# Kernel optimization log

Measured on AMD Instinct MI355X. Metric: run time of the kernel, lower is better.

Reference implementation:

```python
"""Hybrid decoder trunk: 4 layers of a macaron block whose token-mixing sub-layer runs
parallel head groups (Hymba-style): differential attention heads (Diff-Transformer) and
multi-scale causal pooling channel groups (PoolFormer-style), sharing one combined input
projection and one output projection.

Input  x: (BATCH, SEQ, D_MODEL) float32
Output   : (BATCH, SEQ, D_MODEL) float32
"""
import math
import jax, jax.numpy as jnp
from jax import lax

D_MODEL = 1024
BATCH = 1
SEQ = 16384
DEPTH = 4

MIX_WIDTH = D_MODEL
ATTN_WIDTH = MIX_WIDTH // 2
POOL_WIDTH = MIX_WIDTH - ATTN_WIDTH
DIFF_HEAD_DIM = 64
N_DIFF_HEADS = ATTN_WIDTH // (2 * DIFF_HEAD_DIM)
N_POOL_GROUPS = 4
POOL_GROUP_WIDTH = POOL_WIDTH // N_POOL_GROUPS
POOL_WINDOWS = (2, 4, 8, 16)
D_FF = ((8 * D_MODEL // 3 + 255) // 256) * 256
IN_WIDTH = 3 * ATTN_WIDTH + POOL_WIDTH
ROPE_THETA = 10000.0
Q_BLOCK = 128
NORM_EPS = 1e-6


def rms_norm(x, g):
    xf = x.astype(jnp.float32)
    y = xf * lax.rsqrt(jnp.mean(xf * xf, axis=-1, keepdims=True) + NORM_EPS)
    return (y * g.astype(jnp.float32)).astype(x.dtype)


def swiglu(h, w_gate, w_up, w_down):
    return (jax.nn.silu(h @ w_gate) * (h @ w_up)) @ w_down


def rope_tables(seq, dim):
    inv_freq = ROPE_THETA ** (-jnp.arange(0, dim, 2, dtype=jnp.float32) / dim)
    ang = jnp.arange(seq, dtype=jnp.float32)[:, None] * inv_freq[None, :]
    ang = jnp.concatenate([ang, ang], axis=-1)
    return jnp.cos(ang), jnp.sin(ang)


def apply_rope(t, cos, sin):
    half = t.shape[-1] // 2
    t1, t2 = t[..., :half], t[..., half:]
    rot = jnp.concatenate([-t2, t1], axis=-1)
    c = cos[None, :, None, None, :]
    s = sin[None, :, None, None, :]
    return (t.astype(jnp.float32) * c + rot.astype(jnp.float32) * s).astype(t.dtype)


def diff_attention(q, k, v, lam):
    """Causal differential attention swept over 128-query blocks.
    q, k: (B, S, H, 2, d) (maps 1 and 2), v: (B, S, H, 2d), lam: scalar.
    Returns (B, S, H, 2d) = (softmax(Q1K1^T) - lam * softmax(Q2K2^T)) V."""
    B, S, H, _, d = q.shape
    nb = S // Q_BLOCK
    scale = d ** -0.5
    kt = jnp.transpose(k, (0, 2, 3, 1, 4))
    vt = jnp.transpose(v, (0, 2, 1, 3))
    qb = (q * scale).reshape(B, nb, Q_BLOCK, H, 2, d).transpose(1, 0, 3, 4, 2, 5)
    key_pos = jnp.arange(S, dtype=jnp.int32)
    starts = jnp.arange(nb, dtype=jnp.int32) * Q_BLOCK

    def block(args):
        q_blk, start = args
        s = jnp.einsum('bhcqd,bhckd->bhcqk', q_blk, kt).astype(jnp.float32)
        q_pos = start + jnp.arange(Q_BLOCK, dtype=jnp.int32)
        mask = key_pos[None, :] <= q_pos[:, None]
        s = jnp.where(mask, s, -jnp.inf)
        p = jax.nn.softmax(s, axis=-1)
        a = p[:, :, 0] - lam * p[:, :, 1]
        return jnp.einsum('bhqk,bhke->bhqe', a.astype(v.dtype), vt)

    out = lax.map(block, (qb, starts))
    return out.transpose(1, 0, 3, 2, 4).reshape(B, S, H, 2 * d)


def pool_mixer(u, w, scale):
    """Multi-scale causal pooling: group g averages over a trailing window POOL_WINDOWS[g]
    (cumulative-sum form, count excludes positions before 0), minus the token itself,
    then a per-group linear map and a per-channel scale. u: (B, S, POOL_WIDTH)."""
    B, S, _ = u.shape
    ug = u.reshape(B, S, N_POOL_GROUPS, POOL_GROUP_WIDTH).astype(jnp.float32)
    cs = jnp.cumsum(ug, axis=1)
    cs = jnp.concatenate([jnp.zeros_like(cs[:, :1]), cs], axis=1)
    pos = jnp.arange(S, dtype=jnp.int32)[:, None]
    win = jnp.array(POOL_WINDOWS, dtype=jnp.int32)[None, :]
    lo = jnp.maximum(pos + 1 - win, 0)
    grp = jnp.arange(N_POOL_GROUPS, dtype=jnp.int32)[None, :]
    window_sum = cs[:, 1:] - cs[:, lo, grp]
    count = jnp.minimum(pos + 1, win).astype(jnp.float32)
    diff = (window_sum / count[None, :, :, None] - ug).astype(u.dtype)
    y = jnp.einsum('bsgc,gce->bsge', diff, w).reshape(B, S, POOL_WIDTH)
    return y * scale


def setup_inputs(seed: int = 0) -> dict:
    key = jax.random.key(seed)
    ks = jax.random.split(key, 24)
    f32 = jnp.float32

    def normal(k, shape, s):
        return jax.random.normal(k, shape, dtype=f32) * s

    def gain(k, shape):
        return 1.0 + normal(k, shape, 0.02)

    return {
        "x": normal(ks[0], (BATCH, SEQ, D_MODEL), 1.0),
        "ffn1_norm": gain(ks[1], (DEPTH, D_MODEL)),
        "ffn1_w_gate": normal(ks[2], (DEPTH, D_MODEL, D_FF), D_MODEL ** -0.5),
        "ffn1_w_up": normal(ks[3], (DEPTH, D_MODEL, D_FF), D_MODEL ** -0.5),
        "ffn1_w_down": normal(ks[4], (DEPTH, D_FF, D_MODEL), D_FF ** -0.5),
        "mix_norm": gain(ks[5], (DEPTH, D_MODEL)),
        "w_in": normal(ks[6], (DEPTH, D_MODEL, IN_WIDTH), D_MODEL ** -0.5),
        "lambda_q1": normal(ks[7], (DEPTH, DIFF_HEAD_DIM), 0.1),
        "lambda_k1": normal(ks[8], (DEPTH, DIFF_HEAD_DIM), 0.1),
        "lambda_q2": normal(ks[9], (DEPTH, DIFF_HEAD_DIM), 0.1),
        "lambda_k2": normal(ks[10], (DEPTH, DIFF_HEAD_DIM), 0.1),
        "subln_gain": gain(ks[11], (DEPTH, 2 * DIFF_HEAD_DIM)),
        "pool_w": normal(ks[12], (DEPTH, N_POOL_GROUPS, POOL_GROUP_WIDTH, POOL_GROUP_WIDTH), POOL_GROUP_WIDTH ** -0.5),
        "pool_scale": gain(ks[13], (DEPTH, POOL_WIDTH)),
        "w_out": normal(ks[14], (DEPTH, MIX_WIDTH, D_MODEL), MIX_WIDTH ** -0.5),
        "ffn2_norm": gain(ks[15], (DEPTH, D_MODEL)),
        "ffn2_w_gate": normal(ks[16], (DEPTH, D_MODEL, D_FF), D_MODEL ** -0.5),
        "ffn2_w_up": normal(ks[17], (DEPTH, D_MODEL, D_FF), D_MODEL ** -0.5),
        "ffn2_w_down": normal(ks[18], (DEPTH, D_FF, D_MODEL), D_FF ** -0.5),
        "final_norm": gain(ks[19], (D_MODEL,)),
    }


def reference(x, ffn1_norm, ffn1_w_gate, ffn1_w_up, ffn1_w_down, mix_norm, w_in,
              lambda_q1, lambda_k1, lambda_q2, lambda_k2, subln_gain, pool_w, pool_scale,
              w_out, ffn2_norm, ffn2_w_gate, ffn2_w_up, ffn2_w_down, final_norm):
    B, S, _ = x.shape
    H, d = N_DIFF_HEADS, DIFF_HEAD_DIM
    cos, sin = rope_tables(S, d)

    for l in range(DEPTH):
        h = rms_norm(x, ffn1_norm[l])
        x = x + 0.5 * swiglu(h, ffn1_w_gate[l], ffn1_w_up[l], ffn1_w_down[l])

        h = rms_norm(x, mix_norm[l])
        proj = h @ w_in[l]
        q = proj[..., :ATTN_WIDTH].reshape(B, S, H, 2, d)
        k = proj[..., ATTN_WIDTH:2 * ATTN_WIDTH].reshape(B, S, H, 2, d)
        v = proj[..., 2 * ATTN_WIDTH:3 * ATTN_WIDTH].reshape(B, S, H, 2 * d)
        u = proj[..., 3 * ATTN_WIDTH:]

        q = apply_rope(q, cos, sin)
        k = apply_rope(k, cos, sin)
        lam_init = 0.8 - 0.6 * math.exp(-0.3 * l)
        lam = (jnp.exp(jnp.sum(lambda_q1[l].astype(jnp.float32) * lambda_k1[l].astype(jnp.float32)))
               - jnp.exp(jnp.sum(lambda_q2[l].astype(jnp.float32) * lambda_k2[l].astype(jnp.float32)))
               + lam_init)
        o = diff_attention(q, k, v, lam)
        o = rms_norm(o, subln_gain[l]) * (1.0 - lam_init)
        o = o.reshape(B, S, ATTN_WIDTH)

        p = pool_mixer(u, pool_w[l], pool_scale[l])

        x = x + jnp.concatenate([o, p], axis=-1) @ w_out[l]

        h = rms_norm(x, ffn2_norm[l])
        x = x + 0.5 * swiglu(h, ffn2_w_gate[l], ffn2_w_up[l], ffn2_w_down[l])

    return rms_norm(x, final_norm)
```

## Files before the change

### kernel.hip

```cpp
#include <hip/hip_runtime.h>
#include <hip/hip_cooperative_groups.h>
#include <cstdio>
#include <cstdint>
namespace cg = cooperative_groups;
namespace pg8 {
#define PG8_LAS __attribute__((address_space(3)))
typedef unsigned short bf16_t;
typedef short bf16x8 __attribute__((ext_vector_type(8)));
typedef float f32x4 __attribute__((ext_vector_type(4)));
typedef unsigned u32x4 __attribute__((ext_vector_type(4)));
constexpr int BM = 256, BK = 64, HALF = 128, HTB = HALF * BK * 2  , STAGE_BYTES = 8 * HTB, NXCD = 8, WGM = 8;

__host__ __device__ __forceinline__ int lds_byte(int r, int c) { const int st = (r >> 4) * 2 + (c >> 5), rr = r & 15, cc = c & 31, ob = rr * 64 + cc * 2; return st * 1024 + (ob ^ (((ob >> 9) & 1) << 5)); }
__host__ __device__ __forceinline__ void stage_rc(int b, int& R, int& C) { const int st = b / 1024, sb = b % 1024, swz = sb ^ (((sb >> 9) & 1) << 5); R = (st >> 1) * 16 + swz / 64; C = (st & 1) * 32 + (swz % 64) / 2; }
__host__ __device__ __forceinline__ int perm32(int rho) { const int n = rho >> 4, i = rho & 15; return 8 * (i >> 2) + 4 * n + (i & 3); }

struct Unit { int pm, pn; };
struct Gemm { const bf16_t* A; const bf16_t* Bt; int M, N, K; };

struct StaticOrder {
    int nM, nN, nwg, G, c;
    __host__ __device__ void init(int M, int N, int G_, int c_) { nM = M / BM; nN = N / BM; nwg = nM * nN; G = G_; c = c_; }
    __host__ __device__ bool next(int i, Unit& u) const {
        const long L = (long)i * G + c; if (L >= nwg) return false;
        int wgid = (int)L; { const int q = nwg / NXCD, r = nwg % NXCD, xcd = wgid % NXCD, off = wgid / NXCD; wgid = (xcd < r ? xcd * (q + 1) : r * (q + 1) + (xcd - r) * q) + off; }
        const int nig = WGM * nN, gid = wgid / nig, fm = gid * WGM, gsz = (nM - fm) < WGM ? (nM - fm) : WGM;
        u.pm = fm + ((wgid % nig) % gsz); u.pn = (wgid % nig) / gsz; return true;
    }
    __device__ __forceinline__ void a_ready(const Unit&) const {}
    __device__ __forceinline__ void done(const Unit&) const {}
};

__device__ __forceinline__ unsigned cvt_pk_bf16(float lo, float hi) { unsigned r; asm volatile("v_cvt_pk_bf16_f32 %0, %1, %2" : "=v"(r) : "v"(lo), "v"(hi)); return r; }
typedef float f32x2 __attribute__((ext_vector_type(2)));
__device__ __forceinline__ f32x2 gelu_pk(f32x2 v) {
    const f32x2 av = __builtin_elementwise_abs(v), d = av * 0.2316418882f + 1.0f;
    f32x2 t; t.x = __builtin_amdgcn_rcpf(d.x); t.y = __builtin_amdgcn_rcpf(d.y);
    f32x2 q = t * 0.5307027145f + (-0.7265760135f); q = q * t + 0.7107068705f; q = q * t + (-0.142248368f); q = q * t + 0.127414796f; q = q * t;
    const f32x2 s = (v * v) * (-0.72134752044f);
    f32x2 e; e.x = __builtin_amdgcn_exp2f(s.x); e.y = __builtin_amdgcn_exp2f(s.y);
    const f32x2 m = v * (q * e), r = v - m;
    f32x2 o; o.x = v.x < 0.f ? m.x : r.x; o.y = v.y < 0.f ? m.y : r.y; return o;
}

template <int ACT  > struct EpiBf16 {
    static constexpr bool PERM = true, AFTER_DRAIN = false; static_assert(ACT == 0 || ACT == 1, "EpiBf16: ACT is 0 (none) or 1 (gelu_pk)");
    bf16_t* O; int ldc; const float* bias; int split_cols; size_t split_stride; float scale0;
    __device__ __forceinline__ void operator()(const f32x4 (&acc)[2][2][4][2], const Unit& u, int wr, int wc, int fr, int fq) const {
        const int row0 = u.pm * BM + wr * 64 + fr; int colt = u.pn * BM; bf16_t* base = O;
        float sc = 1.f; if (split_cols) { const int t = colt / split_cols; base += (size_t)t * split_stride; colt -= t * split_cols; if (t == 0) sc = scale0; }
        const int col0 = colt + wc * 32 + 8 * fq, bcol0 = u.pn * BM + wc * 32 + 8 * fq;
        f32x4 bv[2][2];
#pragma unroll
        for (int bj = 0; bj < 2; ++bj)
#pragma unroll
            for (int n = 0; n < 2; ++n) bv[bj][n] = bias ? *(const f32x4*)(bias + bcol0 + bj * HALF + 4 * n) : (f32x4){0.f, 0.f, 0.f, 0.f};
#pragma unroll
        for (int ai = 0; ai < 2; ++ai)
#pragma unroll
            for (int m = 0; m < 4; ++m) { bf16_t* rowp = base + (size_t)(row0 + ai * HALF + m * 16) * ldc + col0;
#pragma unroll
                for (int bj = 0; bj < 2; ++bj) { f32x4 v0 = acc[ai][bj][m][0] + bv[bj][0], v1 = acc[ai][bj][m][1] + bv[bj][1];
                    if (ACT == 1) { f32x2 a = gelu_pk((f32x2){v0[0], v0[1]}), b = gelu_pk((f32x2){v0[2], v0[3]}), c = gelu_pk((f32x2){v1[0], v1[1]}), d = gelu_pk((f32x2){v1[2], v1[3]});
                        v0 = (f32x4){a.x, a.y, b.x, b.y}; v1 = (f32x4){c.x, c.y, d.x, d.y}; }
                    v0 = v0 * sc; v1 = v1 * sc; u32x4 w; w.x = cvt_pk_bf16(v0[0], v0[1]); w.y = cvt_pk_bf16(v0[2], v0[3]); w.z = cvt_pk_bf16(v1[0], v1[1]); w.w = cvt_pk_bf16(v1[2], v1[3]);
                    *(u32x4*)(rowp + bj * HALF) = w; } }
    }
};
__device__ __forceinline__ float rs_from_ss(const float* p) { const f32x4 a = ((const f32x4*)p)[0], b = ((const f32x4*)p)[1], c = ((const f32x4*)p)[2], d = ((const f32x4*)p)[3];
    const float ss = (((a[0] + a[1]) + (a[2] + a[3])) + ((b[0] + b[1]) + (b[2] + b[3]))) + (((c[0] + c[1]) + (c[2] + c[3])) + ((d[0] + d[1]) + (d[2] + d[3])));
    return __builtin_amdgcn_rsqf(ss * (1.0f / 1024.0f) + 1e-6f); }
struct EpiGateUp {
    static constexpr bool PERM = true, AFTER_DRAIN = false;
    bf16_t* H; const float* rowss;
    __device__ __forceinline__ void operator()(const f32x4 (&acc)[2][2][4][2], const Unit& u, int wr, int wc, int fr, int fq) const {
        const int row0 = u.pm * BM + wr * 64 + fr; const int col0 = u.pn * HALF + wc * 32 + 8 * fq;
#pragma unroll
        for (int ai = 0; ai < 2; ++ai)
#pragma unroll
            for (int m = 0; m < 4; ++m) { const int row = row0 + ai * HALF + m * 16; const float r = rs_from_ss(rowss + (size_t)row * 16);
                float hv[8];
#pragma unroll
                for (int n = 0; n < 2; ++n)
#pragma unroll
                    for (int e = 0; e < 4; ++e) { const float g = acc[ai][0][m][n][e] * r, up = acc[ai][1][m][n][e] * r;
                        const float sg = g * __builtin_amdgcn_rcpf(1.0f + __builtin_amdgcn_exp2f(g * -1.4426950408889634f)); hv[n * 4 + e] = sg * up; }
                u32x4 w; w.x = cvt_pk_bf16(hv[0], hv[1]); w.y = cvt_pk_bf16(hv[2], hv[3]); w.z = cvt_pk_bf16(hv[4], hv[5]); w.w = cvt_pk_bf16(hv[6], hv[7]);
                *(u32x4*)(H + (size_t)row * 2816 + col0) = w; }
    }
};
struct EpiResid {
    static constexpr bool PERM = true, AFTER_DRAIN = false;
    const float* xin; float* xout; bf16_t* xb; float* rowss_next; float alpha;
    __device__ __forceinline__ void operator()(const f32x4 (&acc)[2][2][4][2], const Unit& u, int wr, int wc, int fr, int fq) const {
        const int row0 = u.pm * BM + wr * 64 + fr; const int col0 = u.pn * BM + wc * 32 + 8 * fq;
#pragma unroll
        for (int ai = 0; ai < 2; ++ai)
#pragma unroll
            for (int m = 0; m < 4; ++m) { const int row = row0 + ai * HALF + m * 16; float ss = 0.f;
#pragma unroll
                for (int bj = 0; bj < 2; ++bj) { const size_t off = (size_t)row * 1024 + col0 + bj * HALF;
                    const f32x4 a0 = *(const f32x4*)(xin + off), a1 = *(const f32x4*)(xin + off + 4);
                    const f32x4 v0 = a0 + acc[ai][bj][m][0] * alpha, v1 = a1 + acc[ai][bj][m][1] * alpha;
                    *(f32x4*)(xout + off) = v0; *(f32x4*)(xout + off + 4) = v1;
                    ss += (v0[0] * v0[0] + v0[1] * v0[1]) + (v0[2] * v0[2] + v0[3] * v0[3]) + (v1[0] * v1[0] + v1[1] * v1[1]) + (v1[2] * v1[2] + v1[3] * v1[3]);
                    u32x4 w; w.x = cvt_pk_bf16(v0[0], v0[1]); w.y = cvt_pk_bf16(v0[2], v0[3]); w.z = cvt_pk_bf16(v1[0], v1[1]); w.w = cvt_pk_bf16(v1[2], v1[3]);
                    *(u32x4*)(xb + off) = w; }
                ss += __shfl_xor(ss, 16); ss += __shfl_xor(ss, 32);
                if (fq == 0) rowss_next[(size_t)row * 16 + u.pn * 4 + wc] = ss; }
    }
};
struct EpiQKVU {
    static constexpr bool PERM = true, AFTER_DRAIN = false;
    bf16_t* O; const float* rowss; const float* rope;
    __device__ __forceinline__ void operator()(const f32x4 (&acc)[2][2][4][2], const Unit& u, int wr, int wc, int fr, int fq) const {
        const int row0 = u.pm * BM + wr * 64 + fr; const int col0 = u.pn * BM + wc * 32 + 8 * fq; const int sec = u.pn >> 1;
        const int j0 = 16 * (wc & 1) + 4 * fq;
#pragma unroll
        for (int ai = 0; ai < 2; ++ai)
#pragma unroll
            for (int m = 0; m < 4; ++m) { const int row = row0 + ai * HALF + m * 16; float r = rs_from_ss(rowss + (size_t)row * 16); if (sec == 0) r *= 0.125f * 1.4426950408889634f;
                f32x4 cs0 = (f32x4){1.f, 0.f, 1.f, 0.f}, cs1 = cs0;
                if (sec < 2) { const f32x4* rp = (const f32x4*)(rope + ((size_t)row * 32 + j0) * 2); cs0 = rp[0]; cs1 = rp[1]; }
#pragma unroll
                for (int bj = 0; bj < 2; ++bj) { const f32x4 v0 = acc[ai][bj][m][0] * r, v1 = acc[ai][bj][m][1] * r;
                    const float o0 = v0[0] * cs0[0] - v0[1] * cs0[1], o1 = v0[1] * cs0[0] + v0[0] * cs0[1];
                    const float o2 = v0[2] * cs0[2] - v0[3] * cs0[3], o3 = v0[3] * cs0[2] + v0[2] * cs0[3];
                    const float o4 = v1[0] * cs1[0] - v1[1] * cs1[1], o5 = v1[1] * cs1[0] + v1[0] * cs1[1];
                    const float o6 = v1[2] * cs1[2] - v1[3] * cs1[3], o7 = v1[3] * cs1[2] + v1[2] * cs1[3];
                    u32x4 w; w.x = cvt_pk_bf16(o0, o1); w.y = cvt_pk_bf16(o2, o3); w.z = cvt_pk_bf16(o4, o5); w.w = cvt_pk_bf16(o6, o7);
                    *(u32x4*)(O + (size_t)row * 2048 + col0 + bj * HALF) = w; } }
    }
};

template <class Epi, class Sched, bool ALIGN_EPI = false, bool SP2 = false>
__device__ __forceinline__ void gemm_phase(PG8_LAS unsigned char* lds, const Gemm g, const Sched& S, const Epi& E) {
    int tid_ = threadIdx.x; asm volatile("" : "+v"(tid_));
    const int tid = tid_, wid = __builtin_amdgcn_readfirstlane(tid >> 6), lane = tid & 63, wr = wid >> 2, wc = wid & 3, fr = lane & 15, fq = lane >> 4;
    const int K = g.K, nt = K / BK;
    unsigned voffA[2], voffB[2];
#pragma unroll
    for (int i = 0; i < 2; ++i) { int R, C; stage_rc(tid * 16 + i * 8192, R, C); const int Rb = Epi::PERM ? ((R & ~31) + perm32(R & 31)) : R;
        voffA[i] = (unsigned)(R * K + C) * 2u; voffB[i] = (unsigned)(Rb * K + C) * 2u; }
    const size_t kstep = (size_t)(BK * 2);
    const size_t hstep = (size_t)HALF * K * 2;
    const size_t tstep = 2 * hstep;
    const unsigned ldsw = (unsigned)wid * 1024u;
    const int aoff = lds_byte(wr * 64 + fr, fq * 8), boff = lds_byte(wc * 32 + fr, fq * 8);
#define PG8_SA(b, h) (((b) * 2 + (h)) * HTB)
#define PG8_SB(b, h) ((4 + (b) * 2 + (h)) * HTB)
#define PG8_STAGE(bufoff, gbase, voff) do { _Pragma("unroll") for (int _i = 0; _i < 2; ++_i) \
        __builtin_amdgcn_global_load_lds((const unsigned*)((const char*)(gbase) + (voff)[_i]), (PG8_LAS unsigned*)(lds + (bufoff) + ldsw + _i * 8192), 16, 0, 0); } while (0)
#define PG8_LDA(dst, b, h) do { _Pragma("unroll") for (int m = 0; m < 4; ++m) _Pragma("unroll") for (int k = 0; k < 2; ++k) dst[m][k] = *(const PG8_LAS bf16x8*)(lds + PG8_SA(b, h) + aoff + m * 2048 + k * 1024); } while (0)
#define PG8_LDB(dst, b, h) do { _Pragma("unroll") for (int n = 0; n < 2; ++n) _Pragma("unroll") for (int k = 0; k < 2; ++k) dst[n][k] = *(const PG8_LAS bf16x8*)(lds + PG8_SB(b, h) + boff + n * 2048 + k * 1024); } while (0)
#define PG8_MMA(ai, bj, At, Bt) do { __builtin_amdgcn_s_setprio(1); _Pragma("unroll") for (int m = 0; m < 4; ++m) _Pragma("unroll") for (int n = 0; n < 2; ++n) _Pragma("unroll") for (int k = 0; k < 2; ++k) \
        acc[ai][bj][m][n] = __builtin_amdgcn_mfma_f32_16x16x32_bf16(Bt[n][k], At[m][k], acc[ai][bj][m][n], 0, 0, 0); __builtin_amdgcn_s_setprio(0); } while (0)
#define PG8_WAIT_V(n) asm volatile("s_waitcnt vmcnt(" #n ")" ::: "memory")
#define PG8_WAIT_L(n) asm volatile("s_waitcnt lgkmcnt(" #n ")" ::: "memory")
#define PG8_BAR __builtin_amdgcn_s_barrier()
#define PG8_SCHED __builtin_amdgcn_sched_barrier(0)
    Unit cur, nxt; int ui = 0;
    if (!S.next(0, cur)) return;
    f32x4 acc[2][2][4][2];
#pragma unroll
    for (int a = 0; a < 2; ++a)
#pragma unroll
        for (int b = 0; b < 2; ++b)
#pragma unroll
            for (int m = 0; m < 4; ++m)
#pragma unroll
                for (int n = 0; n < 2; ++n) acc[a][b][m][n] = (f32x4){0.f, 0.f, 0.f, 0.f};
    bf16x8 At[4][2], B0[2][2], B1[2][2];
    const char* cA = (const char*)g.A + (size_t)cur.pm * tstep; const char* cB = (const char*)g.Bt + (size_t)cur.pn * tstep;
    S.a_ready(cur);
    if constexpr (SP2) {
        PG8_STAGE(PG8_SB(0, 0), cB, voffB); PG8_STAGE(PG8_SB(0, 1), cB + hstep, voffB); PG8_STAGE(PG8_SA(0, 0), cA, voffA); PG8_STAGE(PG8_SA(0, 1), cA + hstep, voffA);
        if (wr == 1) PG8_BAR;
        PG8_WAIT_V(2); PG8_BAR;
        PG8_STAGE(PG8_SB(1, 0), cB + kstep, voffB); PG8_STAGE(PG8_SA(1, 0), cA + kstep, voffA); PG8_STAGE(PG8_SB(1, 1), cB + hstep + kstep, voffB);
        PG8_WAIT_V(6); PG8_BAR;
    } else {
        PG8_STAGE(PG8_SB(0, 0), cB, voffB); PG8_STAGE(PG8_SA(0, 0), cA, voffA); PG8_STAGE(PG8_SB(0, 1), cB + hstep, voffB); PG8_STAGE(PG8_SA(0, 1), cA + hstep, voffA);
        if (wr == 1) PG8_BAR;
        PG8_WAIT_V(4); PG8_BAR;
        PG8_STAGE(PG8_SB(1, 0), cB + kstep, voffB); PG8_STAGE(PG8_SA(1, 0), cA + kstep, voffA); PG8_STAGE(PG8_SB(1, 1), cB + hstep + kstep, voffB);
        PG8_WAIT_V(6); PG8_BAR;
    }
    for (;;) {
        const bool has_next = S.next(ui + 1, nxt);
        const char* nA = has_next ? (const char*)g.A + (size_t)nxt.pm * tstep : cA; const char* nB = has_next ? (const char*)g.Bt + (size_t)nxt.pn * tstep : cB;
        for (int t = 0; t < nt; t += 2) {
            const bool last = (t == nt - 2);
            const char* a1 = cA + (size_t)(t + 1) * kstep;
            const char* a2 = last ? nA : cA + (size_t)(t + 2) * kstep; const char* b2 = last ? nB : cB + (size_t)(t + 2) * kstep;
            const char* a3 = a2 + kstep; const char* b3 = b2 + kstep;
            if (last && has_next) S.a_ready(nxt);
            if constexpr (SP2) {
            PG8_LDB(B0, 0, 0); PG8_LDB(B1, 0, 1); PG8_SCHED; PG8_LDA(At, 0, 0); PG8_STAGE(PG8_SA(1, 1), a1 + hstep, voffA);
            PG8_WAIT_V(8); PG8_WAIT_L(0); PG8_BAR; PG8_MMA(0, 0, At, B0); PG8_MMA(0, 1, At, B1); PG8_BAR; PG8_SCHED;
            PG8_LDA(At, 0, 1); PG8_STAGE(PG8_SB(0, 0), b2, voffB); PG8_STAGE(PG8_SB(0, 1), b2 + hstep, voffB); PG8_STAGE(PG8_SA(0, 0), a2, voffA);
            PG8_WAIT_V(8); PG8_WAIT_L(0); PG8_BAR; PG8_MMA(1, 0, At, B0); PG8_MMA(1, 1, At, B1); PG8_BAR; PG8_SCHED;
            PG8_LDB(B0, 1, 0); PG8_LDB(B1, 1, 1); PG8_SCHED; PG8_LDA(At, 1, 0); PG8_STAGE(PG8_SA(0, 1), a2 + hstep, voffA);
            PG8_WAIT_V(8); PG8_WAIT_L(0); PG8_BAR; PG8_MMA(0, 0, At, B0); PG8_MMA(0, 1, At, B1); PG8_BAR; PG8_SCHED;
            PG8_LDA(At, 1, 1); PG8_STAGE(PG8_SB(1, 0), b3, voffB); PG8_STAGE(PG8_SB(1, 1), b3 + hstep, voffB); PG8_STAGE(PG8_SA(1, 0), a3, voffA);
            PG8_WAIT_V(8); PG8_WAIT_L(0); PG8_BAR; PG8_MMA(1, 0, At, B0); PG8_MMA(1, 1, At, B1); PG8_BAR; PG8_SCHED;
            } else {
            PG8_LDB(B0, 0, 0); PG8_SCHED; PG8_LDA(At, 0, 0); PG8_STAGE(PG8_SA(1, 1), a1 + hstep, voffA);
            PG8_WAIT_L(8); PG8_BAR; PG8_WAIT_L(0); PG8_MMA(0, 0, At, B0); PG8_BAR; PG8_SCHED;
            PG8_LDB(B1, 0, 1); PG8_STAGE(PG8_SB(0, 0), b2, voffB);
            PG8_BAR; PG8_WAIT_L(0); PG8_MMA(0, 1, At, B1); PG8_BAR;
            PG8_LDA(At, 0, 1); PG8_STAGE(PG8_SA(0, 0), a2, voffA);
            PG8_BAR; PG8_WAIT_L(0); PG8_MMA(1, 0, At, B0); PG8_BAR; PG8_SCHED;
            PG8_STAGE(PG8_SB(0, 1), b2 + hstep, voffB);
            PG8_WAIT_V(6); PG8_BAR; PG8_MMA(1, 1, At, B1); PG8_BAR;
            PG8_LDB(B0, 1, 0); PG8_SCHED; PG8_LDA(At, 1, 0); PG8_STAGE(PG8_SA(0, 1), a2 + hstep, voffA);
            PG8_WAIT_L(8); PG8_BAR; PG8_WAIT_L(0); PG8_MMA(0, 0, At, B0); PG8_BAR; PG8_SCHED;
            PG8_LDB(B1, 1, 1); PG8_STAGE(PG8_SB(1, 0), b3, voffB);
            PG8_BAR; PG8_WAIT_L(0); PG8_MMA(0, 1, At, B1); PG8_BAR;
            PG8_LDA(At, 1, 1); PG8_STAGE(PG8_SA(1, 0), a3, voffA);
            PG8_BAR; PG8_WAIT_L(0); PG8_MMA(1, 0, At, B0); PG8_BAR; PG8_SCHED;
            PG8_STAGE(PG8_SB(1, 1), b3 + hstep, voffB);
            PG8_WAIT_V(6); PG8_BAR; PG8_MMA(1, 1, At, B1); PG8_BAR;
            }
        }
        if constexpr (ALIGN_EPI) { if (wr == 0) PG8_BAR; }
        if constexpr (!Epi::AFTER_DRAIN) { E(acc, cur, wr, wc, fr, fq); S.done(cur); }
        if (!has_next) break;
#pragma unroll
        for (int a = 0; a < 2; ++a)
#pragma unroll
            for (int b = 0; b < 2; ++b)
#pragma unroll
                for (int m = 0; m < 4; ++m)
#pragma unroll
                    for (int n = 0; n < 2; ++n) acc[a][b][m][n] = (f32x4){0.f, 0.f, 0.f, 0.f};
        cur = nxt; cA = nA; cB = nB; ++ui;
        if constexpr (ALIGN_EPI) { if (wr == 1) PG8_BAR; }
    }
    PG8_WAIT_V(0);
    if constexpr (!ALIGN_EPI) { if (wr == 0) PG8_BAR; }
    PG8_BAR;
    if constexpr (Epi::AFTER_DRAIN) { E.fused(acc, cur, wr, wc, fr, fq, lds, wid, lane); S.done(cur); }
#undef PG8_SA
#undef PG8_SB
#undef PG8_STAGE
#undef PG8_LDA
#undef PG8_LDB
#undef PG8_MMA
#undef PG8_WAIT_V
#undef PG8_WAIT_L
#undef PG8_BAR
#undef PG8_SCHED
}
}

#ifndef PG8_SP2
#define PG8_SP2 true
#endif
#ifndef PG8_ALIGN
#define PG8_ALIGN true
#endif
#include <hip/hip_bf16.h>
#include <cmath>
namespace attn_body {
using bf16=__hip_bfloat16;
using bf16x8=__attribute__((ext_vector_type(8)))short;
using s16x4=__attribute__((ext_vector_type(4)))short;
using f32x16=__attribute__((ext_vector_type(16)))float;
using u32x4=__attribute__((ext_vector_type(4)))unsigned;
constexpr int BATCH=1,NHEAD=16,SEQ=16384,D=64,DM=2048,DMO=1024;
constexpr int NW=8,NWA=4,QBLK=32,QB=QBLK*NWA,KVBLK=64,NQB=SEQ/QB;
constexpr int ATTN_PITCH=DM, ATTN_UNIT_ROWS=QB;
__device__ __forceinline__ int crow(int r,int hi){return (r&3)+8*(r>>2)+4*hi;}
#define SBAR() __builtin_amdgcn_sched_barrier(0)
__device__ __forceinline__ void cmask(f32x16&p0,f32x16&p1,int jb,int qrel,int hi){
  const float NEG=-INFINITY; int kb=64*jb+4*hi;
  #pragma unroll
  for(int r=0;r<16;++r){int kv=kb+(r&3)+8*(r>>2); if(kv>qrel)p0[r]=NEG; if(kv+32>qrel)p1[r]=NEG;}
}

constexpr int NSLOT=3, SLOTB=8192;
constexpr int NVSLOT=4, VSLOTB=16384;
constexpr int LDS_K=0, LDS_V=NSLOT*SLOTB, LDS_P=LDS_V+NVSLOT*VSLOTB, LDS_OST=LDS_P+2*NWA*4096, LDS_WS=LDS_OST+NWA*4096, WSF_STRIDE=192, LDS_BYTES=LDS_WS+NWA*WSF_STRIDE*4;
constexpr float C2=0.125f*1.4426950408889634f;
__device__ __forceinline__ void glds16(const void*gsrc,unsigned lds_dst){unsigned keep;
  asm volatile("s_mov_b32 %0, m0\n\ts_mov_b32 m0, %2\n\ts_nop 0\n\tglobal_load_lds_dwordx4 %1, off\n\ts_mov_b32 m0, %0":"=&s"(keep):"v"(gsrc),"s"(lds_dst):"memory");}
__device__ __forceinline__ float max3f(float a,float b,float c){float r;asm("v_max3_f32 %0, %1, %2, %3":"=v"(r):"v"(a),"v"(b),"v"(c));return r;}
__device__ __forceinline__ float max2f(float a,float b){float r;asm("v_max_f32_e32 %0, %1, %2":"=v"(r):"v"(a),"v"(b));return r;}
__device__ __forceinline__ float fadd_s(float a,float b){float r;asm("v_add_f32_e32 %0, %1, %2":"=v"(r):"v"(a),"v"(b));return r;}
__device__ __forceinline__ float fsub_s(float a,float b){float r;asm("v_sub_f32_e32 %0, %1, %2":"=v"(r):"v"(a),"v"(b));return r;}
typedef float f32x2_t __attribute__((ext_vector_type(2))); typedef __bf16 bf16x2_t __attribute__((ext_vector_type(2)));
__device__ __forceinline__ unsigned cvtpk_s(float lo,float hi){f32x2_t v={lo,hi};bf16x2_t b=__builtin_convertvector(v,bf16x2_t);return __builtin_bit_cast(unsigned,b);}
#define WAIT_BAR(N) asm volatile("s_waitcnt vmcnt(" #N ") lgkmcnt(0)\n\ts_barrier":::"memory")

__device__ __forceinline__ void qkt(f32x16&p0,f32x16&p1,const char*Kslot,const bf16x8*qr,const f32x16&negm,int r32,int hi){
  const char*kb=Kslot+hi*1024+r32*16;
  #pragma unroll
  for(int d0=0;d0<4;++d0){
    const bf16x8 b0=*reinterpret_cast<const bf16x8*>(kb+d0*2048);
    const bf16x8 b1=*reinterpret_cast<const bf16x8*>(kb+d0*2048+512);
    if(d0==0){p0=__builtin_amdgcn_mfma_f32_32x32x16_bf16(b0,qr[0],negm,0,0,0);p1=__builtin_amdgcn_mfma_f32_32x32x16_bf16(b1,qr[0],negm,0,0,0);}
    else{p0=__builtin_amdgcn_mfma_f32_32x32x16_bf16(b0,qr[d0],p0,0,0,0);p1=__builtin_amdgcn_mfma_f32_32x32x16_bf16(b1,qr[d0],p1,0,0,0);}}
}
typedef __attribute__((address_space(3))) const char* lds_cptr;
typedef short v4i16_t __attribute__((ext_vector_type(4)));
__device__ __forceinline__ void kload8(bf16x8*kf,lds_cptr kp){
  kf[0]=*(const __attribute__((address_space(3))) bf16x8*)(kp);      kf[1]=*(const __attribute__((address_space(3))) bf16x8*)(kp+512);
  kf[2]=*(const __attribute__((address_space(3))) bf16x8*)(kp+2048); kf[3]=*(const __attribute__((address_space(3))) bf16x8*)(kp+2560);
  kf[4]=*(const __attribute__((address_space(3))) bf16x8*)(kp+4096); kf[5]=*(const __attribute__((address_space(3))) bf16x8*)(kp+4608);
  kf[6]=*(const __attribute__((address_space(3))) bf16x8*)(kp+6144); kf[7]=*(const __attribute__((address_space(3))) bf16x8*)(kp+6656);
}
__device__ __forceinline__ void kload2(bf16x8*kf,lds_cptr kp,int j){ kf[2*j]=*(const __attribute__((address_space(3))) bf16x8*)(kp+j*2048); kf[2*j+1]=*(const __attribute__((address_space(3))) bf16x8*)(kp+j*2048+512); }
__device__ __forceinline__ s16x4 vtr(lds_cptr p){ return __builtin_bit_cast(s16x4,__builtin_amdgcn_ds_read_tr16_b64_v4i16((__attribute__((address_space(3))) v4i16_t*)p)); }
__device__ __forceinline__ float rowmax(const f32x16&p0,const f32x16&p1){
  float a=max3f(p0[0],p0[1],p1[0]),b=max3f(p0[2],p0[3],p1[1]);a=max3f(a,p1[2],p1[3]);
  #pragma unroll
  for(int r=4;r<16;r+=4){a=max3f(a,p0[r],p0[r+1]);b=max3f(b,p0[r+2],p0[r+3]);a=max3f(a,p1[r],p1[r+1]);b=max3f(b,p1[r+2],p1[r+3]);}
  const float m=max2f(a,b);
  auto rr=__builtin_amdgcn_permlane32_swap(__float_as_uint(m),__float_as_uint(m),false,false);
  return max2f(__uint_as_float(rr[0]),__uint_as_float(rr[1]));
}
__device__ __forceinline__ void pv(f32x16*o,int vb,bf16x8 pa0,bf16x8 pa1,bf16x8 pa2,bf16x8 pa3){
  #pragma unroll
  for(int d0=0;d0<2;++d0){s16x4 lo[4],hi[4];
    #pragma unroll
    for(int ks=0;ks<4;++ks){
      asm volatile("ds_read_b64_tr_b16 %0,%1 offset:%c2":"=&v"(lo[ks]):"v"(vb),"i"(d0*4096+ks*1024):"memory");
      asm volatile("ds_read_b64_tr_b16 %0,%1 offset:%c2":"=&v"(hi[ks]):"v"(vb),"i"(d0*4096+ks*1024+512):"memory");}
    asm volatile("s_waitcnt lgkmcnt(0)":::"memory");SBAR();
    #define PK(k) (bf16x8){lo[k][0],lo[k][1],lo[k][2],lo[k][3],hi[k][0],hi[k][1],hi[k][2],hi[k][3]}
    o[d0]=__builtin_amdgcn_mfma_f32_32x32x16_bf16(pa0,PK(0),o[d0],0,0,0);
    o[d0]=__builtin_amdgcn_mfma_f32_32x32x16_bf16(pa1,PK(1),o[d0],0,0,0);
    o[d0]=__builtin_amdgcn_mfma_f32_32x32x16_bf16(pa2,PK(2),o[d0],0,0,0);
    o[d0]=__builtin_amdgcn_mfma_f32_32x32x16_bf16(pa3,PK(3),o[d0],0,0,0);
    #undef PK
  }
}

#ifndef ATTN_STORE16
#define ATTN_STORE16(p,v) (*(u32x4*)(p)=(v))
#endif
template<int THRL> __device__ __forceinline__ void attn_unit(int qb,const bf16*Q,const bf16*__restrict__ K,const bf16*__restrict__ V,bf16*O,char*shm){
  int tid_=threadIdx.x; asm volatile("":"+v"(tid_)); const int tid=tid_,lane=tid&63,r32=lane&31,hi=lane>>5; const int wid=__builtin_amdgcn_readfirstlane(tid>>6);
  const int q0=qb*QB; const int wa=wid&3; const bool roleA=wid<NWA;
  const bf16*Qw=Q+(long)(q0+wa*QBLK)*DM;
  const bf16*Kh=K,*Vh=V;
  const unsigned lds0=(unsigned)(uintptr_t)shm;
  float*wsf=(float*)(shm+LDS_WS)+wa*WSF_STRIDE;
  const bf16*ksrc=Kh+(long)lane*DM+wid*8;
  const bf16*vsrc=Vh+(long)(16*(wid&3)+(lane>>2))*DM+(wid>>2)*32+(lane&3)*8;
  const unsigned kdst=lds0+LDS_K+wid*1024, vdst=lds0+LDS_V+wid*1024;
  #define DMA_K(t,slot) glds16(ksrc+(long)(t)*KVBLK*DM,(unsigned)__builtin_amdgcn_readfirstlane(kdst+(slot)))
  #define VSL(t) ((((t)+4)&3)*VSLOTB)
  #define DMA_V(t) do{ const unsigned vd_=(unsigned)__builtin_amdgcn_readfirstlane(vdst+VSL(t)); glds16(vsrc+(long)(t)*KVBLK*DM,vd_); glds16(vsrc+(long)(t)*KVBLK*DM+64,(unsigned)__builtin_amdgcn_readfirstlane(vd_+8192)); }while(0)
  const int vb0=(int)(lds0+LDS_V)+((lane>>4)&1)*32+(lane&3)*8+(4*hi+((lane&15)>>2))*64;
  const char*Kbase=shm+LDS_K; bf16x8 kf[8];
  const lds_cptr shm3=(lds_cptr)shm; const lds_cptr kp0=shm3+LDS_K+hi*1024+r32*16; const lds_cptr vp0=shm3+LDS_V+((lane>>4)&1)*32+(lane&3)*8+(4*hi+((lane&15)>>2))*64;
  const int NT=(q0+QB)/KVBLK;
  DMA_K(0,0);DMA_V(0);DMA_K(1,SLOTB);
  int sl_cur=0,sl_next=SLOTB;
  #define ROT() do{sl_cur=sl_next;sl_next=(sl_next==(NSLOT-1)*SLOTB)?0:sl_next+SLOTB;}while(0)
  #define ENDW(tt) do{ if((tt)+3<NT){WAIT_BAR(3);} else if((tt)+2<NT){WAIT_BAR(2);} else {WAIT_BAR(0);} }while(0)
  typedef __attribute__((address_space(3))) char* lds_wptr; typedef __attribute__((address_space(3))) u32x4 lds_u32x4;
  if(roleA){
  const lds_wptr pwr0=(lds_wptr)shm+LDS_P+wa*4096+lane*16;
  bf16x8 qr[4];
  #pragma unroll
  for(int d0=0;d0<4;++d0)qr[d0]=*reinterpret_cast<const bf16x8*>(&Qw[(long)r32*DM+d0*16+hi*8]);
  float mhat=0.f,l_reg=0.f;f32x16 o[2];o[0]=f32x16{};o[1]=f32x16{};f32x16 negm=f32x16{};asm volatile("":"+v"(negm));
  const int qrel=wa*QBLK+r32;
  #define CMASK(P0,P1,t) do{int jb_=(t)-(NT-2); if(jb_>=0)cmask(P0,P1,jb_,qrel,hi);}while(0)
  bool resc=false;
  #define START(P0,P1) do{ const float rm=rowmax(P0,P1); resc=false; \
    { const float dl=rm; mhat=fadd_s(mhat,dl); \
      _Pragma("unroll") for(int r=0;r<16;++r){P0[r]=fsub_s(P0[r],dl);P1[r]=fsub_s(P1[r],dl);} \
      _Pragma("unroll") for(int r=0;r<16;++r)negm[r]=-mhat; asm volatile("":"+v"(negm)); } \
    _Pragma("unroll") for(int r=0;r<16;++r)P0[r]=__builtin_amdgcn_exp2f(P0[r]); }while(0)
  #define RESC() do{ if(resc){ asm volatile("s_waitcnt lgkmcnt(0)":::"memory"); \
      _Pragma("unroll") for(int d_=0;d_<2;++d_) _Pragma("unroll") for(int r=0;r<16;++r)o[d_][r]*=wsf[crow(r,hi)]; } }while(0)
  f32x16 pA0,pA1,pB0,pB1;
  DMA_K(2,2*SLOTB);
  WAIT_BAR(3);
  qkt(pA0,pA1,Kbase,qr,negm,r32,hi);asm volatile("s_nop 15\n\ts_nop 7":"+v"(pA0),"+v"(pA1));CMASK(pA0,pA1,0);
  START(pA0,pA1);
  _Pragma("unroll") for(int r=0;r<16;++r)pA1[r]=__builtin_amdgcn_exp2f(pA1[r]);
  WAIT_BAR(0);
  DMA_K(3,0);DMA_V(1);
  ROT();
  kload8(kf,kp0+sl_cur);
  if(NT==2){WAIT_BAR(0);}else{WAIT_BAR(3);}
  s16x4 vlo[8],vhi[8]; u32x4 pw0,pw1,pw2,pw3;
  #define PKW(P,B) cvtpk_s(P[B],P[B+1])
  #define PAF(k) __builtin_bit_cast(bf16x8,pw##k)
  #define VFR(i) (bf16x8){vlo[i][0],vlo[i][1],vlo[i][2],vlo[i][3],vhi[i][0],vhi[i][1],vhi[i][2],vhi[i][3]}
  #define PIN(x) asm volatile("":"+v"(x))
  #define MX3(a,b,c) __builtin_fmaxf(__builtin_fmaxf((a),(b)),(c))
  #define GAPA(MF,A0,A1,A2,A3,W0,W1,PW) do{ MF; sacc+=A0; sacc+=A1; sacc+=A2; sacc+=A3; PIN(sacc); W0; W1; PIN(PW); SBAR(); }while(0)
  #define EX(v) __builtin_amdgcn_exp2f(v)
  #define GAPB(MF,X,B) do{ MF; X[B]=EX(X[B]); X[B+1]=EX(X[B+1]); X[B+2]=EX(X[B+2]); X[B+3]=EX(X[B+3]); PIN(X); SBAR(); }while(0)
  #define VRD(i) do{ vlo[i]=vtr(vp_+(((i)>>2)*4096+((i)&3)*1024)); vhi[i]=vtr(vp_+(((i)>>2)*4096+((i)&3)*1024+512)); }while(0)
  #define KRD(G,j) do{ if(G){ kload2(kf,kp0+sl_next,j); SBAR(); } }while(0)
  #define STEP(C0,C1,P0,P1,t,GK,GV,GL) do{ SBAR(); \
    const lds_cptr vp_=vp0+VSL((t)-1); \
    VRD(0); SBAR(); float sacc=(P0[0]+P0[1]); \
    GAPA(C0=__builtin_amdgcn_mfma_f32_32x32x16_bf16(kf[0],qr[0],negm,0,0,0), P0[2],P0[3],P0[4],P0[5],     pw0[0]=PKW(P0,0), pw0[1]=PKW(P0,2), pw0); \
    VRD(4); SBAR(); GAPA(C1=__builtin_amdgcn_mfma_f32_32x32x16_bf16(kf[1],qr[0],negm,0,0,0), P0[6],P0[7],P0[8],P0[9],     pw0[2]=PKW(P0,4), pw0[3]=PKW(P0,6), pw0); \
    VRD(1); SBAR(); GAPA(C0=__builtin_amdgcn_mfma_f32_32x32x16_bf16(kf[2],qr[1],C0,0,0,0),   P0[10],P0[11],P0[12],P0[13], pw1[0]=PKW(P0,8), pw1[1]=PKW(P0,10), pw1); \
    VRD(5); SBAR(); GAPA(C1=__builtin_amdgcn_mfma_f32_32x32x16_bf16(kf[3],qr[1],C1,0,0,0),   P0[14],P0[15],P1[0],P1[1],   pw1[2]=PKW(P0,12),pw1[3]=PKW(P0,14), pw1); \
    VRD(2); SBAR(); GAPA(C0=__builtin_amdgcn_mfma_f32_32x32x16_bf16(kf[4],qr[2],C0,0,0,0),   P1[2],P1[3],P1[4],P1[5],     pw2[0]=PKW(P1,0), pw2[1]=PKW(P1,2), pw2); \
    VRD(6); SBAR(); GAPA(C1=__builtin_amdgcn_mfma_f32_32x32x16_bf16(kf[5],qr[2],C1,0,0,0),   P1[6],P1[7],P1[8],P1[9],     pw2[2]=PKW(P1,4), pw2[3]=PKW(P1,6), pw2); \
    VRD(3); SBAR(); GAPA(C0=__builtin_amdgcn_mfma_f32_32x32x16_bf16(kf[6],qr[3],C0,0,0,0),   P1[10],P1[11],P1[12],P1[13], pw3[0]=PKW(P1,8), pw3[1]=PKW(P1,10), pw3); \
    VRD(7); SBAR(); GAPA(C1=__builtin_amdgcn_mfma_f32_32x32x16_bf16(kf[7],qr[3],C1,0,0,0),   P1[14],P1[15],0.f,0.f,       pw3[2]=PKW(P1,12),pw3[3]=PKW(P1,14), pw3); \
    l_reg+=sacc; \
    { const lds_wptr pp_=pwr0+((((t)-1)&1)*(NWA*4096)); *(lds_u32x4*)(pp_)=pw0; *(lds_u32x4*)(pp_+1024)=pw1; *(lds_u32x4*)(pp_+2048)=pw2; *(lds_u32x4*)(pp_+3072)=pw3; } \
    if(GK){DMA_K((t)+3,sl_cur);} if(GV){DMA_V((t)+1);} \
    CMASK(C0,C1,t); \
    { float a=MX3(C0[0],C0[1],C1[0]),b=MX3(C0[2],C0[3],C1[1]); a=MX3(a,C1[2],C1[3]); \
      _Pragma("unroll") for(int r=4;r<16;r+=4){a=MX3(a,C0[r],C0[r+1]);b=MX3(b,C0[r+2],C0[r+3]);a=MX3(a,C1[r],C1[r+1]);b=MX3(b,C1[r+2],C1[r+3]);} \
      float rm=__builtin_fmaxf(a,b); { auto rr=__builtin_amdgcn_permlane32_swap(__float_as_uint(rm),__float_as_uint(rm),false,false); rm=__builtin_fmaxf(__uint_as_float(rr[0]),__uint_as_float(rr[1])); } \
      resc=false; \
      if(__builtin_expect(__any(rm>(float)THRL),0)){ const float dl=__builtin_fmaxf(rm,0.f); mhat+=dl; \
        _Pragma("unroll") for(int r=0;r<16;++r){C0[r]-=dl;C1[r]-=dl;} \
        _Pragma("unroll") for(int r=0;r<16;++r)negm[r]=-mhat; asm volatile("":"+v"(negm)); \
        const float f=__builtin_amdgcn_exp2f(-dl); l_reg*=f; if(hi==0){wsf[r32]=f; wsf[64+((t)&1)*32+r32]=f;} resc=true; } \
      if(lane==0)wsf[128+((t)&1)]=resc?1.0f:0.0f; } \
    SBAR(); \
    GAPB(o[0]=__builtin_amdgcn_mfma_f32_32x32x16_bf16(PAF(0),VFR(0),o[0],0,0,0), C0,0); \
    GAPB(o[1]=__builtin_amdgcn_mfma_f32_32x32x16_bf16(PAF(0),VFR(4),o[1],0,0,0), C0,4); \
    KRD(GL,0); GAPB(o[0]=__builtin_amdgcn_mfma_f32_32x32x16_bf16(PAF(1),VFR(1),o[0],0,0,0), C0,8); \
    KRD(GL,1); GAPB(o[1]=__builtin_amdgcn_mfma_f32_32x32x16_bf16(PAF(1),VFR(5),o[1],0,0,0), C0,12); \
    KRD(GL,2); GAPB(o[0]=__builtin_amdgcn_mfma_f32_32x32x16_bf16(PAF(2),VFR(2),o[0],0,0,0), C1,0); \
    KRD(GL,3); GAPB(o[1]=__builtin_amdgcn_mfma_f32_32x32x16_bf16(PAF(2),VFR(6),o[1],0,0,0), C1,4); \
    GAPB(o[0]=__builtin_amdgcn_mfma_f32_32x32x16_bf16(PAF(3),VFR(3),o[0],0,0,0), C1,8); \
    GAPB(o[1]=__builtin_amdgcn_mfma_f32_32x32x16_bf16(PAF(3),VFR(7),o[1],0,0,0), C1,12); \
    }while(0)
  int t=1;
  #undef CMASK
  #define CMASK(P0,P1,t) do{}while(0)
  for(;t+5<NT;t+=2){
    STEP(pB0,pB1,pA0,pA1,t,true,true,true);     WAIT_BAR(3); RESC(); ROT();
    STEP(pA0,pA1,pB0,pB1,t+1,true,true,true);   WAIT_BAR(3); RESC(); ROT();
  }
  #undef CMASK
  #define CMASK(P0,P1,t) do{int jb_=(t)-(NT-2); if(jb_>=0)cmask(P0,P1,jb_,qrel,hi);}while(0)
  for(;t+1<NT;t+=2){
    STEP(pB0,pB1,pA0,pA1,t,(t+3<NT),(t+1<NT),(t+1<NT));       ENDW(t);   RESC(); ROT();
    STEP(pA0,pA1,pB0,pB1,t+1,(t+4<NT),(t+2<NT),(t+2<NT));     ENDW(t+1); RESC(); ROT();
  }
  STEP(pB0,pB1,pA0,pA1,NT-1,false,false,false); RESC();
  { float sacc=pB0[0]+pB0[1]; _Pragma("unroll") for(int r=2;r<16;++r)sacc+=pB0[r]; _Pragma("unroll") for(int r=0;r<16;++r)sacc+=pB1[r]; l_reg+=sacc;
    pw0=(u32x4){PKW(pB0,0),PKW(pB0,2),PKW(pB0,4),PKW(pB0,6)};pw1=(u32x4){PKW(pB0,8),PKW(pB0,10),PKW(pB0,12),PKW(pB0,14)};pw2=(u32x4){PKW(pB1,0),PKW(pB1,2),PKW(pB1,4),PKW(pB1,6)};pw3=(u32x4){PKW(pB1,8),PKW(pB1,10),PKW(pB1,12),PKW(pB1,14)};
    { const lds_wptr pp_=pwr0+(((NT-1)&1)*(NWA*4096)); *(lds_u32x4*)(pp_)=pw0; *(lds_u32x4*)(pp_+1024)=pw1; *(lds_u32x4*)(pp_+2048)=pw2; *(lds_u32x4*)(pp_+3072)=pw3; }
    SBAR(); pv(o,vb0+VSL(NT-1),PAF(0),PAF(1),PAF(2),PAF(3)); }
  #undef PKW
  #undef PAF
  #undef VFR
  #undef PIN
  #undef MX3
  #undef GAPA
  #undef GAPB
  #undef EX
  #undef VRD
  #undef KRD
  #undef STEP
  {auto rr=__builtin_amdgcn_permlane32_swap(__float_as_uint(l_reg),__float_as_uint(l_reg),false,false);l_reg=__uint_as_float(rr[0])+__uint_as_float(rr[1]);}
  if(hi==0)wsf[32+r32]=l_reg;asm volatile("s_waitcnt lgkmcnt(0)":::"memory");
  WAIT_BAR(0);
  float rli[16];
  #pragma unroll
  for(int r=0;r<16;++r)rli[r]=__builtin_amdgcn_rcpf(wsf[32+crow(r,hi)]);
  bf16*Ow=O+(long)(q0+wa*QBLK)*DMO;
  { bf16*stg=(bf16*)(shm+LDS_OST)+wa*2048;
    #pragma unroll
    for(int r=0;r<16;++r){const int orow=crow(r,hi);
      #pragma unroll
      for(int d0=0;d0<2;++d0)stg[orow*64+d0*32+r32]=__float2bfloat16(o[d0][r]*rli[r]);}
    asm volatile("s_waitcnt lgkmcnt(0)":::"memory");
    #pragma unroll
    for(int i=0;i<4;++i){const int row=i*8+(lane>>3),ch=lane&7; const u32x4 v=*(const u32x4*)(stg+row*64+ch*8); ATTN_STORE16(Ow+(long)row*DMO+ch*8,v);} }
  } else {
    f32x16 o[2];o[0]=f32x16{};o[1]=f32x16{};
    const lds_cptr prd0=shm3+LDS_P+wa*4096+lane*16;
    #define PVB(tt) do{ const lds_cptr pp_=prd0+(((tt)&1)*(NWA*4096)); \
      const bf16x8 a0_=*(const __attribute__((address_space(3))) bf16x8*)(pp_),a1_=*(const __attribute__((address_space(3))) bf16x8*)(pp_+1024),a2_=*(const __attribute__((address_space(3))) bf16x8*)(pp_+2048),a3_=*(const __attribute__((address_space(3))) bf16x8*)(pp_+3072); \
      pv(o,vb0+8192+VSL(tt),a0_,a1_,a2_,a3_); }while(0)
    #define RESCB(ts) do{ if(wsf[128+((ts)&1)]!=0.0f){ _Pragma("unroll") for(int d_=0;d_<2;++d_) _Pragma("unroll") for(int r=0;r<16;++r)o[d_][r]*=wsf[64+((ts)&1)*32+crow(r,hi)]; } }while(0)
    #define STEPB(t,GK,GV) do{ if(GK){DMA_K((t)+3,sl_cur);} if(GV){DMA_V((t)+1);} if((t)>=2){ PVB((t)-2); RESCB((t)-1); } }while(0)
    DMA_K(2,2*SLOTB);
    WAIT_BAR(3);
    WAIT_BAR(0);
    DMA_K(3,0);DMA_V(1);
    ROT();
    if(NT==2){WAIT_BAR(0);}else{WAIT_BAR(3);}
    int t=1;
    for(;t+5<NT;t+=2){
      STEPB(t,true,true);     WAIT_BAR(3); ROT();
      STEPB(t+1,true,true);   WAIT_BAR(3); ROT();
    }
    for(;t+1<NT;t+=2){
      STEPB(t,(t+3<NT),(t+1<NT));       ENDW(t);   ROT();
      STEPB(t+1,(t+4<NT),(t+2<NT));     ENDW(t+1); ROT();
    }
    STEPB(NT-1,false,false);
    WAIT_BAR(0);
    PVB(NT-2); RESCB(NT-1); PVB(NT-1);
    float rli[16];
    #pragma unroll
    for(int r=0;r<16;++r)rli[r]=__builtin_amdgcn_rcpf(wsf[32+crow(r,hi)]);
    bf16*Ow=O+(long)(q0+wa*QBLK)*DMO+64;
    { bf16*stg=(bf16*)(shm+LDS_P)+wa*2048;
      #pragma unroll
      for(int r=0;r<16;++r){const int orow=crow(r,hi);
        #pragma unroll
        for(int d0=0;d0<2;++d0)stg[orow*64+d0*32+r32]=__float2bfloat16(o[d0][r]*rli[r]);}
      asm volatile("s_waitcnt lgkmcnt(0)":::"memory");
      #pragma unroll
      for(int i=0;i<4;++i){const int row=i*8+(lane>>3),ch=lane&7; const u32x4 v=*(const u32x4*)(stg+row*64+ch*8); ATTN_STORE16(Ow+(long)row*DMO+ch*8,v);} }
    #undef PVB
    #undef RESCB
    #undef STEPB
  }
  asm volatile("s_waitcnt lgkmcnt(0)\n\ts_barrier":::"memory");
  #undef DMA_K
  #undef DMA_V
  #undef CMASK
  #undef START
  #undef RESC
  #undef ROT
  #undef VSL
  #undef ENDW
}
constexpr int ATTN_LDS_BYTES=LDS_BYTES;
struct AttnTensors { const bf16* Q; const bf16* K; const bf16* V; bf16* O; };
struct AttnUnit { int hc; int qb; };
struct StaticOrder {
  int vcu, G, bx;
  __device__ __forceinline__ StaticOrder(int grid,int block):vcu((grid%8==0)?(block%8)*(grid/8)+block/8:block),G(grid),bx(block){}
  __device__ __forceinline__ bool next(int i,AttnUnit&u)const{
    if(G==256){ if(i>=4)return false; const int s=vcu&31; u.hc=vcu>>5; u.qb=(i==0)?127-s:(i==1)?64+s:(i==2)?63-s:s; return true; }
    const int idx=i*G+bx; if(idx>=8*NQB)return false; u.hc=idx&7; u.qb=NQB-1-(idx>>3); return true; }
};
template<class Sched,int THRL=8> __device__ __forceinline__ void attn_phase(char*lds,const AttnTensors&T,const Sched&S){
  AttnUnit u;
  for(int i=0;S.next(i,u);++i){ const int h=u.hc>>1,c=u.hc&1;
    attn_unit<THRL>(u.qb,T.Q+h*128+c*64,T.K+h*128+c*64,T.V+h*128,T.O+u.hc*128,lds); }
}
#undef SBAR
#undef WAIT_BAR
}
constexpr int NWAVES = 8;
constexpr int M = 16384, D = 1024, FF = 2816, NGU = 2 * FF, NIN = 2048, DEPTH = 4;
constexpr size_t MiB = 1u << 20;
constexpr size_t WS_ROWSS = 1 * MiB;
constexpr size_t WS_ROPE = 2 * MiB;
constexpr size_t WS_XB = 8 * MiB;
constexpr size_t WS_H = 40 * MiB;
constexpr size_t WS_QKVU = 40 * MiB;
constexpr size_t WS_OBUF = 104 * MiB;
constexpr size_t WS_CAT = 136 * MiB;
constexpr size_t WS_W = 168 * MiB;
constexpr size_t OFF_GU1 = 0, OFF_DN1 = 11 * MiB, OFF_IN = 16 * MiB + 512 * 1024, OFF_OUT = 20 * MiB + 512 * 1024, OFF_GU2 = 22 * MiB + 512 * 1024, OFF_DN2 = 33 * MiB + 512 * 1024, W_LAYER = 39 * MiB;
constexpr size_t WS_END = WS_W + DEPTH * W_LAYER;
static_assert(attn_body::ATTN_LDS_BYTES <= 147392 && (size_t)NGU * D * 2 == 11 * MiB && (size_t)D * FF * 2 == 5 * MiB + 512 * 1024 && WS_H + (size_t)M * FF * 2 <= WS_CAT && WS_ROWSS + 16 * (size_t)M * 4 <= WS_ROPE && WS_ROPE + (size_t)M * 64 * 4 <= WS_XB, "ws map");
constexpr int LDS_BYTES = 147456;

#define LAS __attribute__((address_space(3)))
typedef unsigned short bf16;
typedef unsigned v4u __attribute__((ext_vector_type(4)));
typedef unsigned v2u __attribute__((ext_vector_type(2)));
typedef float f32x4 __attribute__((ext_vector_type(4)));
#define LDS_WAIT() asm volatile("s_waitcnt lgkmcnt(0)" ::: "memory")
__device__ __forceinline__ unsigned f2bf(float f) { unsigned u = __builtin_bit_cast(unsigned, f); return (u + 0x7fffu + ((u >> 16) & 1u)) >> 16; }
__device__ __forceinline__ unsigned pk2(float lo, float hi) { return f2bf(lo) | (f2bf(hi) << 16); }
__device__ __forceinline__ float bflo(unsigned w) { return __builtin_bit_cast(float, w << 16); }
__device__ __forceinline__ float bfhi(unsigned w) { return __builtin_bit_cast(float, w & 0xffff0000u); }
__device__ __forceinline__ float wave_sum(float v) {
#pragma unroll
    for (int o = 1; o < 64; o <<= 1) v += __shfl_xor(v, o);
    return v;
}
__device__ __forceinline__ void tr_item(const float* W, int N, int k0, int n0, const float* gk, bf16* WT, int Kd, int rbase, int rstride, int lane) {
    const int kblk = lane & 7, n4 = lane >> 3;
    const float* src = W + (size_t)(k0 + 8 * kblk) * N + n0 + 4 * n4;
    f32x4 v[8];
#pragma unroll
    for (int i = 0; i < 8; ++i) v[i] = __builtin_nontemporal_load((const f32x4*)(src + (size_t)i * N));
    if (gk) { const f32x4 g0 = *(const f32x4*)(gk + k0 + 8 * kblk), g1 = *(const f32x4*)(gk + k0 + 8 * kblk + 4);
#pragma unroll
        for (int i = 0; i < 4; ++i) { v[i] = v[i] * g0[i]; v[4 + i] = v[4 + i] * g1[i]; } }
#pragma unroll
    for (int e = 0; e < 4; ++e) { v4u o; o.x = pk2(v[0][e], v[1][e]); o.y = pk2(v[2][e], v[3][e]); o.z = pk2(v[4][e], v[5][e]); o.w = pk2(v[6][e], v[7][e]);
        *(v4u*)(WT + (size_t)(rbase + (4 * n4 + e) * rstride) * Kd + k0 + 8 * kblk) = o; }
}

#define XB_TMO      128
#define XB_XCNT(j)  (256  + 64 * (j))
#define XB_XSUB(j)  (1280 + 64 * (j))
#define XB_XGEN(j)  (2304 + 64 * (j))
#define XB_TOP      3328
#define XB_TOPGEN   3392
#define XCD_BAR_WORDS 3456
#define XB_SPIN_CAP (1u << 18)

__device__ __forceinline__ unsigned xb_ld(unsigned* p)              { return __hip_atomic_load(p, __ATOMIC_RELAXED, __HIP_MEMORY_SCOPE_AGENT); }
__device__ __forceinline__ unsigned xb_add(unsigned* p, unsigned v) { return __hip_atomic_fetch_add(p, v, __ATOMIC_RELAXED, __HIP_MEMORY_SCOPE_AGENT); }
__device__ __forceinline__ unsigned xb_xcc_id() { return (unsigned)__builtin_amdgcn_s_getreg((3 << 11) | 20) & 0xFu; }
#define XB_SPIN(cond, bar) do { unsigned _sp = 0; while (cond) { __builtin_amdgcn_s_sleep(1); \
    if ((++_sp & 255u) == 0u) { if (xb_ld(&(bar)[XB_TMO])) break; if (_sp > XB_SPIN_CAP) { atomicAdd(&(bar)[XB_TMO], 1u); break; } } } } while (0)

struct XcdBarrier {
    unsigned* bar; unsigned x;
    volatile LAS unsigned* st;
};

__device__ __forceinline__ XcdBarrier xcd_barrier_post(unsigned* bar, volatile LAS unsigned* st) {
    XcdBarrier b; b.bar = bar; b.x = xb_xcc_id(); b.st = st;
    if (threadIdx.x == 0) (void)xb_add(&bar[XB_XCNT(b.x)], 1u);
    return b;
}
__device__ __forceinline__ void xcd_barrier_complete(unsigned* bar, unsigned x, unsigned& nloc, unsigned& nx) {
    const unsigned G = gridDim.x * gridDim.y * gridDim.z;
    unsigned sum, cnt, mine, sp = 0u;
    for (;;) {
        sum = 0u; cnt = 0u; mine = 0u;
#pragma unroll
        for (unsigned j = 0; j < 16; ++j) { const unsigned c = xb_ld(&bar[XB_XCNT(j)]); sum += c; cnt += (c > 0u) ? 1u : 0u; mine = (j == x) ? c : mine; }
        if (sum == G) break;
        __builtin_amdgcn_s_sleep(1);
        if ((++sp & 255u) == 0u) { if (xb_ld(&bar[XB_TMO])) break; if (sp > XB_SPIN_CAP) { atomicAdd(&bar[XB_TMO], 1u); break; } }
    }
    nloc = mine > 0u ? mine : 1u; nx = cnt > 0u ? cnt : 1u;
}

__device__ __forceinline__ void xcd_barrier(const XcdBarrier& b) {
    asm volatile("s_waitcnt vmcnt(0)" ::: "memory");
    __syncthreads();
    if (threadIdx.x == 0) {
        unsigned* bar = b.bar;
        __builtin_amdgcn_s_waitcnt(0);
        unsigned nloc = b.st[0], nx = b.st[1];
        if (nloc == 0u) { xcd_barrier_complete(bar, b.x, nloc, nx); b.st[0] = nloc; b.st[1] = nx; }
        const unsigned old = xb_add(&bar[XB_XSUB(b.x)], 1u);
        const unsigned gen = old / nloc;
        if (old + 1u == (gen + 1u) * nloc) {
            __builtin_amdgcn_fence(__ATOMIC_RELEASE, "agent");
            asm volatile("s_waitcnt vmcnt(0)" ::: "memory");
            const unsigned og = xb_add(&bar[XB_TOP], 1u);
            const unsigned tg = og / nx;
            if (og + 1u == (tg + 1u) * nx) xb_add(&bar[XB_TOPGEN], 1u);
            else XB_SPIN(xb_ld(&bar[XB_TOPGEN]) == tg, bar);
            __builtin_amdgcn_fence(__ATOMIC_ACQUIRE, "agent");
            xb_add(&bar[XB_XGEN(b.x)], 1u);
            asm volatile("s_waitcnt vmcnt(0)" ::: "memory");
        } else {
            XB_SPIN(xb_ld(&bar[XB_XGEN(b.x)]) == gen, bar);
            __builtin_amdgcn_fence(__ATOMIC_ACQUIRE, "agent");
            asm volatile("s_waitcnt vmcnt(0)" ::: "memory");
        }
    }
    __syncthreads();
}

struct Args { const float* in[20]; float* out; unsigned char* wsp; };
typedef __attribute__((address_space(1))) unsigned char* gptr_t;
__device__ __forceinline__ gptr_t fresh_ptr(unsigned char* p) { asm volatile("" : "+s"(p)); return (gptr_t)p; }

__global__ void __launch_bounds__(NWAVES * 64, 2) hymba_fwd(Args args) {
    extern __shared__ __attribute__((aligned(16))) unsigned char lds[];
    LAS unsigned char* L = (LAS unsigned char*)lds;
    const int tid = threadIdx.x, lane = tid & 63, wave = __builtin_amdgcn_readfirstlane(tid >> 6);
    const int G = gridDim.x, bx = blockIdx.x;
    const int gw = bx * NWAVES + wave, NGW = G * NWAVES;
    const int gtid = bx * (NWAVES * 64) + tid, NT = G * NWAVES * 64;
#define ws (fresh_ptr(args.wsp))
#define rowss ((float*)(unsigned char*)(ws + WS_ROWSS))
#define rope ((float*)(unsigned char*)(ws + WS_ROPE))
#define XB ((bf16*)(unsigned char*)(ws + WS_XB))
#define HB ((bf16*)(unsigned char*)(ws + WS_H))
#define QKVU ((bf16*)(unsigned char*)(ws + WS_QKVU))
#define OBUF ((bf16*)(unsigned char*)(ws + WS_OBUF))
#define CAT ((bf16*)(unsigned char*)(ws + WS_CAT))
#define xout ((float*)(unsigned char*)fresh_ptr((unsigned char*)args.out))
    { volatile LAS unsigned* st0 = (volatile LAS unsigned*)(L + 147392); if (tid < 2) st0[tid] = 0u; }
    __syncthreads();
    const XcdBarrier gbar = xcd_barrier_post((unsigned*)args.wsp, (volatile LAS unsigned*)(L + 147392));

    {
        constexpr int IT_G = 16 * 88, IT_D = 44 * 32, IT_IN = 16 * 64, IT_OUT = 8 * 32, IT_LAYER = 4 * IT_G + 2 * IT_D + IT_IN + IT_OUT;
        static_assert(IT_G == IT_D, "item decode");
        for (int it = gw; it < DEPTH * IT_LAYER; it += NGW) {
            const int l = it / IT_LAYER; int r = it % IT_LAYER; unsigned char* wl = (unsigned char*)(ws + WS_W + (size_t)l * W_LAYER);
            if (r < 6 * IT_G) {
                const int f = r / (3 * IT_G), q = r % (3 * IT_G), kind = q / IT_G, i = q % IT_G;
                if (kind < 2) { const float* W = args.in[(f ? 16 : 2) + kind] + (size_t)l * D * FF; const int kb = i / 88, nb = i % 88, n0 = 32 * nb;
                    tr_item(W, FF, 64 * kb, n0, args.in[f ? 15 : 1] + l * D, (bf16*)(wl + (f ? OFF_GU2 : OFF_GU1)), D, (n0 >> 7) * 256 + kind * 128 + (n0 & 127), 1, lane); }
                else { const float* W = args.in[f ? 18 : 4] + (size_t)l * FF * D; const int kb = i / 32, nb = i % 32;
                    tr_item(W, D, 64 * kb, 32 * nb, nullptr, (bf16*)(wl + (f ? OFF_DN2 : OFF_DN1)), FF, 32 * nb, 1, lane); }
            } else { r -= 6 * IT_G;
                if (r < IT_IN) { const float* W = args.in[6] + (size_t)l * D * NIN; const int kb = r / 64, nb = r % 64, n0 = 32 * nb; int rbase = n0, rstride = 1;
                    if (n0 < 1024) { const int d0 = n0 & 63; rbase = (n0 - d0) + (d0 ? 1 : 0); rstride = 2; }
                    tr_item(W, NIN, 64 * kb, n0, args.in[5] + l * D, (bf16*)(wl + OFF_IN), D, rbase, rstride, lane); }
                else { r -= IT_IN; const float* W = args.in[14] + (size_t)l * D * D; const int kb = r / 32, nb = r % 32;
                    tr_item(W, D, 64 * kb, 32 * nb, nullptr, (bf16*)(wl + OFF_OUT), D, 32 * nb, 1, lane); }
            }
        }
        for (int it = gw; it < DEPTH * 1024; it += NGW) {
            const int l = it >> 10, r = it & 1023, g = r >> 8, cb = (r >> 4) & 15, nb = r & 15, c0 = cb * 8, n = nb * 64 + lane;
            const float* pw = args.in[12] + ((size_t)(l * 4 + g) * 128 + c0) * 128; const float* ps = args.in[13] + l * 512 + g * 128;
            const float* wo = args.in[14] + (size_t)l * D * D + (size_t)(512 + g * 128) * D + n;
            float a[8];
#pragma unroll
            for (int j = 0; j < 8; ++j) a[j] = 0.f;
            for (int e = 0; e < 128; ++e) { const float w = wo[(size_t)e * D] * ps[e];
#pragma unroll
                for (int j = 0; j < 8; ++j) a[j] += pw[j * 128 + e] * w; }
            v4u o; o.x = pk2(a[0], a[1]); o.y = pk2(a[2], a[3]); o.z = pk2(a[4], a[5]); o.w = pk2(a[6], a[7]);
            *(v4u*)((bf16*)(unsigned char*)(ws + WS_W + (size_t)l * W_LAYER + OFF_OUT) + (size_t)n * D + 512 + g * 128 + c0) = o;
        }
        for (int i = gtid; i < M * 32; i += NT) { const int s = i >> 5, j = i & 31; const float inv = (float)pow(10000.0, -(double)j / 32.0); const float ang = (float)s * inv;
            const double a = (double)ang; rope[2 * i] = (float)cos(a); rope[2 * i + 1] = (float)sin(a); }
        for (int m = gw; m < M; m += NGW) { const f32x4* xr = (const f32x4*)(args.in[0] + (size_t)m * D) + lane; f32x4 v[4]; float s = 0.f;
#pragma unroll
            for (int j = 0; j < 4; ++j) { v[j] = xr[64 * j]; s += (v[j].x * v[j].x + v[j].y * v[j].y) + (v[j].z * v[j].z + v[j].w * v[j].w); }
            s = wave_sum(s); if (lane < 16) rowss[(size_t)m * 16 + lane] = (lane == 0) ? s : 0.f;
            v2u* o8 = (v2u*)(XB + (size_t)m * D) + lane;
#pragma unroll
            for (int j = 0; j < 4; ++j) { v2u w; w.x = pk2(v[j].x, v[j].y); w.y = pk2(v[j].z, v[j].w); o8[64 * j] = w; } }
    }
    cg::this_grid().sync();


    for (int step = 0; step < 3 * DEPTH; ++step) {
        const int l = step / 3, kind = step % 3;
#define wl ((unsigned char*)(ws + WS_W + (size_t)l * W_LAYER))
        if (kind != 1) {
            const int f = kind >> 1;
            { pg8::Gemm g{XB, (const bf16*)(wl + (f ? OFF_GU2 : OFF_GU1)), M, NGU, D}; pg8::StaticOrder S; S.init(M, NGU, G, bx);
              pg8::EpiGateUp E{HB, rowss};
              pg8::gemm_phase<pg8::EpiGateUp, pg8::StaticOrder, PG8_ALIGN, PG8_SP2>(L, g, S, E); }
            xcd_barrier(gbar);
            { pg8::Gemm g{HB, (const bf16*)(wl + (f ? OFF_DN2 : OFF_DN1)), M, D, FF}; pg8::StaticOrder S; S.init(M, D, G, bx);
              pg8::EpiResid E{(const float*)(unsigned char*)fresh_ptr((unsigned char*)((step == 0) ? args.in[0] : args.out)), xout, XB, rowss, 0.5f};
              pg8::gemm_phase<pg8::EpiResid, pg8::StaticOrder, PG8_ALIGN, PG8_SP2>(L, g, S, E); }
            xcd_barrier(gbar);
        } else {
            { pg8::Gemm g{XB, (const bf16*)(wl + OFF_IN), M, NIN, D}; pg8::StaticOrder S; S.init(M, NIN, G, bx);
              pg8::EpiQKVU E{QKVU, rowss, rope};
              pg8::gemm_phase<pg8::EpiQKVU, pg8::StaticOrder, PG8_ALIGN, PG8_SP2>(L, g, S, E); }
            xcd_barrier(gbar);
            { const attn_body::AttnTensors AT{(const attn_body::bf16*)QKVU, (const attn_body::bf16*)(QKVU + 512), (const attn_body::bf16*)(QKVU + 1024), (attn_body::bf16*)OBUF};
              const attn_body::StaticOrder S(G, bx);
              attn_body::attn_phase<attn_body::StaticOrder>((char*)lds, AT, S); }
            xcd_barrier(gbar);
            {
                const float li = 0.8f - 0.6f * expf(-0.3f * (float)l);
                const float s1 = wave_sum(args.in[7][l * 64 + lane] * args.in[8][l * 64 + lane]), s2 = wave_sum(args.in[9][l * 64 + lane] * args.in[10][l * 64 + lane]);
                const float lam = expf(s1) - expf(s2) + li;
                const int hd = lane >> 4, j0 = (lane & 15) * 8;
                float gn[8];
#pragma unroll
                for (int j = 0; j < 8; ++j) gn[j] = args.in[11][l * 128 + j0 + j] * (1.0f - li);
                const int win = 2 << hd;
                for (int m = gw; m < M; m += NGW) {
                    const v4u a = *(const v4u*)(OBUF + (size_t)m * 1024 + hd * 256 + j0), b = *(const v4u*)(OBUF + (size_t)m * 1024 + hd * 256 + 128 + j0);
                    float o[8];
                    o[0] = bflo(a.x) - lam * bflo(b.x); o[1] = bfhi(a.x) - lam * bfhi(b.x); o[2] = bflo(a.y) - lam * bflo(b.y); o[3] = bfhi(a.y) - lam * bfhi(b.y);
                    o[4] = bflo(a.z) - lam * bflo(b.z); o[5] = bfhi(a.z) - lam * bfhi(b.z); o[6] = bflo(a.w) - lam * bflo(b.w); o[7] = bfhi(a.w) - lam * bfhi(b.w);
                    float ss = 0.f;
#pragma unroll
                    for (int j = 0; j < 8; ++j) ss += o[j] * o[j];
                    ss += __shfl_xor(ss, 1); ss += __shfl_xor(ss, 2); ss += __shfl_xor(ss, 4); ss += __shfl_xor(ss, 8);
                    const float rr = __builtin_amdgcn_rsqf(ss * (1.0f / 128.0f) + 1e-6f);
                    v4u w; w.x = pk2(o[0] * rr * gn[0], o[1] * rr * gn[1]); w.y = pk2(o[2] * rr * gn[2], o[3] * rr * gn[3]); w.z = pk2(o[4] * rr * gn[4], o[5] * rr * gn[5]); w.w = pk2(o[6] * rr * gn[6], o[7] * rr * gn[7]);
                    *(v4u*)(CAT + (size_t)m * 1024 + hd * 128 + j0) = w;
                    const bf16* up = QKVU + (size_t)m * 2048 + 1536 + hd * 128 + j0;
                    const v4u u0 = *(const v4u*)up;
                    float sm[8] = {bflo(u0.x), bfhi(u0.x), bflo(u0.y), bfhi(u0.y), bflo(u0.z), bfhi(u0.z), bflo(u0.w), bfhi(u0.w)};
                    float us[8];
#pragma unroll
                    for (int j = 0; j < 8; ++j) us[j] = sm[j];
                    for (int t = 1; t < win; ++t) { if (m - t >= 0) { const v4u ut = *(const v4u*)(up - (size_t)t * 2048);
                        sm[0] += bflo(ut.x); sm[1] += bfhi(ut.x); sm[2] += bflo(ut.y); sm[3] += bfhi(ut.y); sm[4] += bflo(ut.z); sm[5] += bfhi(ut.z); sm[6] += bflo(ut.w); sm[7] += bfhi(ut.w); } }
                    const float ic = 1.0f / (float)((m + 1 < win) ? (m + 1) : win);
                    v4u d; d.x = pk2(sm[0] * ic - us[0], sm[1] * ic - us[1]); d.y = pk2(sm[2] * ic - us[2], sm[3] * ic - us[3]); d.z = pk2(sm[4] * ic - us[4], sm[5] * ic - us[5]); d.w = pk2(sm[6] * ic - us[6], sm[7] * ic - us[7]);
                    *(v4u*)(CAT + (size_t)m * 1024 + 512 + hd * 128 + j0) = d;
                }
            }
            xcd_barrier(gbar);
            { pg8::Gemm g{CAT, (const bf16*)(wl + OFF_OUT), M, D, D}; pg8::StaticOrder S; S.init(M, D, G, bx);
              pg8::EpiResid E{xout, xout, XB, rowss, 1.0f};
              pg8::gemm_phase<pg8::EpiResid, pg8::StaticOrder, PG8_ALIGN, PG8_SP2>(L, g, S, E); }
            xcd_barrier(gbar);
        }
    }
    for (int m = gw; m < M; m += NGW) { f32x4* xr = (f32x4*)(xout + (size_t)m * D) + lane; const f32x4* gr = (const f32x4*)args.in[19] + lane;
        const float r = pg8::rs_from_ss(rowss + (size_t)m * 16);
#pragma unroll
        for (int j = 0; j < 4; ++j) { const f32x4 v = xr[64 * j], gg = gr[64 * j]; xr[64 * j] = v * r * gg; } }
}

#undef wl
#undef ws
#undef rowss
#undef rope
#undef XB
#undef HB
#undef QKVU
#undef OBUF
#undef CAT
#undef xout
extern "C" void kernel_launch(void* const* d_in, const int* in_sizes, int n_in, void* d_out, int out_size, void* d_ws, size_t ws_size, hipStream_t stream) {
    static int grid_blocks = 0;
    if (grid_blocks == 0) {
        if (n_in != 20 || out_size != M * D || ws_size < WS_END) { fprintf(stderr, "kernel_launch: unexpected shapes (n_in %d out %d ws %zu, need %zu)\n", n_in, out_size, ws_size, (size_t)WS_END); grid_blocks = -1; return; }
        int dev = 0, cus = 0, per_cu = 0;
        (void)hipGetDevice(&dev); (void)hipDeviceGetAttribute(&cus, hipDeviceAttributeMultiprocessorCount, dev);
        if (hipFuncSetAttribute((const void*)hymba_fwd, hipFuncAttributeMaxDynamicSharedMemorySize, LDS_BYTES) != hipSuccess) { fprintf(stderr, "kernel_launch: hipFuncSetAttribute failed\n"); grid_blocks = -1; return; }
        if (hipOccupancyMaxActiveBlocksPerMultiprocessor(&per_cu, (const void*)hymba_fwd, NWAVES * 64, LDS_BYTES) != hipSuccess || per_cu < 1) { fprintf(stderr, "kernel_launch: occupancy query says %d\n", per_cu); per_cu = 1; }
        (void)hipGetLastError();
        grid_blocks = cus * per_cu;
    }
    if (grid_blocks < 0) return;
    if (hipMemsetAsync(d_ws, 0, 65536, stream) != hipSuccess) { fprintf(stderr, "kernel_launch: memset failed\n"); return; }
    Args a{};
    for (int i = 0; i < 20; ++i) a.in[i] = (const float*)d_in[i];
    a.out = (float*)d_out; a.wsp = (unsigned char*)d_ws;
    void* kargs[] = {&a};
    hipError_t e = hipLaunchCooperativeKernel((const void*)hymba_fwd, dim3(grid_blocks), dim3(NWAVES * 64), kargs, LDS_BYTES, stream);
    if (e != hipSuccess) fprintf(stderr, "cooperative launch failed: %s (grid %d)\n", hipGetErrorString(e), grid_blocks);
}
```

Before: 5.564 ms.

## Double query rows per attention wave and pad QKVU row pitch

Reworks the differential-attention unit so each softmax wave handles two 32-row query sub-blocks (256 queries per unit), reusing each loaded K tile across both. The PV waves now accumulate full 128-wide outputs for both sub-blocks. The old hand-interleaved software pipeline is replaced by a simpler rolled loop with a 3-slot K/V ring. The QKVU buffer row pitch is padded from 2048 to 2112 elements to avoid LDS/cache bank conflicts on strided loads. This halves the unit count per block and cuts K/V reloads, at the cost of more registers and the loss of the fine-grained MFMA/exp interleaving.

```diff
diff --git a/kernel.hip b/kernel.hip
--- a/kernel.hip
+++ b/kernel.hip
@@ -129,7 +129,7 @@
                     const float o4 = v1[0] * cs1[0] - v1[1] * cs1[1], o5 = v1[1] * cs1[0] + v1[0] * cs1[1];
                     const float o6 = v1[2] * cs1[2] - v1[3] * cs1[3], o7 = v1[3] * cs1[2] + v1[2] * cs1[3];
                     u32x4 w; w.x = cvt_pk_bf16(o0, o1); w.y = cvt_pk_bf16(o2, o3); w.z = cvt_pk_bf16(o4, o5); w.w = cvt_pk_bf16(o6, o7);
-                    *(u32x4*)(O + (size_t)row * 2048 + col0 + bj * HALF) = w; } }
+                    *(u32x4*)(O + (size_t)row * 2112 + col0 + bj * HALF) = w; } }
     }
 };
 
@@ -268,8 +268,8 @@
 using s16x4=__attribute__((ext_vector_type(4)))short;
 using f32x16=__attribute__((ext_vector_type(16)))float;
 using u32x4=__attribute__((ext_vector_type(4)))unsigned;
-constexpr int BATCH=1,NHEAD=16,SEQ=16384,D=64,DM=2048,DMO=1024;
-constexpr int NW=8,NWA=4,QBLK=32,QB=QBLK*NWA,KVBLK=64,NQB=SEQ/QB;
+constexpr int BATCH=1,NHEAD=16,SEQ=16384,D=64,DM=2112,DMO=1024;
+constexpr int NW=8,NWA=4,QBLK=32,RB=2,QB=QBLK*RB*NWA,KVBLK=64,NQB=SEQ/QB;
 constexpr int ATTN_PITCH=DM, ATTN_UNIT_ROWS=QB;
 __device__ __forceinline__ int crow(int r,int hi){return (r&3)+8*(r>>2)+4*hi;}
 #define SBAR() __builtin_amdgcn_sched_barrier(0)
@@ -280,8 +280,8 @@
 }
 
 constexpr int NSLOT=3, SLOTB=8192;
-constexpr int NVSLOT=4, VSLOTB=16384;
-constexpr int LDS_K=0, LDS_V=NSLOT*SLOTB, LDS_P=LDS_V+NVSLOT*VSLOTB, LDS_OST=LDS_P+2*NWA*4096, LDS_WS=LDS_OST+NWA*4096, WSF_STRIDE=192, LDS_BYTES=LDS_WS+NWA*WSF_STRIDE*4;
+constexpr int NVSLOT=3, VSLOTB=16384;
+constexpr int LDS_K=0, LDS_V=NSLOT*SLOTB, LDS_P=LDS_V+NVSLOT*VSLOTB, LDS_WS=LDS_P+2*RB*NWA*4096, WSF_STRIDE=256, LDS_BYTES=LDS_WS+NWA*WSF_STRIDE*4;
 constexpr float C2=0.125f*1.4426950408889634f;
 __device__ __forceinline__ void glds16(const void*gsrc,unsigned lds_dst){unsigned keep;
   asm volatile("s_mov_b32 %0, m0\n\ts_mov_b32 m0, %2\n\ts_nop 0\n\tglobal_load_lds_dwordx4 %1, off\n\ts_mov_b32 m0, %0":"=&s"(keep):"v"(gsrc),"s"(lds_dst):"memory");}
@@ -343,192 +343,116 @@
 template<int THRL> __device__ __forceinline__ void attn_unit(int qb,const bf16*Q,const bf16*__restrict__ K,const bf16*__restrict__ V,bf16*O,char*shm){
   int tid_=threadIdx.x; asm volatile("":"+v"(tid_)); const int tid=tid_,lane=tid&63,r32=lane&31,hi=lane>>5; const int wid=__builtin_amdgcn_readfirstlane(tid>>6);
   const int q0=qb*QB; const int wa=wid&3; const bool roleA=wid<NWA;
-  const bf16*Qw=Q+(long)(q0+wa*QBLK)*DM;
-  const bf16*Kh=K,*Vh=V;
   const unsigned lds0=(unsigned)(uintptr_t)shm;
   float*wsf=(float*)(shm+LDS_WS)+wa*WSF_STRIDE;
-  const bf16*ksrc=Kh+(long)lane*DM+wid*8;
-  const bf16*vsrc=Vh+(long)(16*(wid&3)+(lane>>2))*DM+(wid>>2)*32+(lane&3)*8;
+  const bf16*ksrc=K+(long)lane*DM+wid*8;
+  const bf16*vsrc=V+(long)(16*(wid&3)+(lane>>2))*DM+(wid>>2)*32+(lane&3)*8;
   const unsigned kdst=lds0+LDS_K+wid*1024, vdst=lds0+LDS_V+wid*1024;
-  #define DMA_K(t,slot) glds16(ksrc+(long)(t)*KVBLK*DM,(unsigned)__builtin_amdgcn_readfirstlane(kdst+(slot)))
-  #define VSL(t) ((((t)+4)&3)*VSLOTB)
-  #define DMA_V(t) do{ const unsigned vd_=(unsigned)__builtin_amdgcn_readfirstlane(vdst+VSL(t)); glds16(vsrc+(long)(t)*KVBLK*DM,vd_); glds16(vsrc+(long)(t)*KVBLK*DM+64,(unsigned)__builtin_amdgcn_readfirstlane(vd_+8192)); }while(0)
-  const int vb0=(int)(lds0+LDS_V)+((lane>>4)&1)*32+(lane&3)*8+(4*hi+((lane&15)>>2))*64;
-  const char*Kbase=shm+LDS_K; bf16x8 kf[8];
-  const lds_cptr shm3=(lds_cptr)shm; const lds_cptr kp0=shm3+LDS_K+hi*1024+r32*16; const lds_cptr vp0=shm3+LDS_V+((lane>>4)&1)*32+(lane&3)*8+(4*hi+((lane&15)>>2))*64;
+  #define DMA_K(t,s3) glds16(ksrc+(long)(t)*KVBLK*DM,(unsigned)__builtin_amdgcn_readfirstlane(kdst+(s3)*SLOTB))
+  #define DMA_V(t,s3) do{ const unsigned vd_=(unsigned)__builtin_amdgcn_readfirstlane(vdst+(s3)*VSLOTB); glds16(vsrc+(long)(t)*KVBLK*DM,vd_); glds16(vsrc+(long)(t)*KVBLK*DM+64,(unsigned)__builtin_amdgcn_readfirstlane(vd_+8192)); }while(0)
+  const lds_cptr shm3=(lds_cptr)shm;
+  typedef __attribute__((address_space(3))) char* lds_wptr; typedef __attribute__((address_space(3))) u32x4 lds_u32x4;
   const int NT=(q0+QB)/KVBLK;
-  DMA_K(0,0);DMA_V(0);DMA_K(1,SLOTB);
-  int sl_cur=0,sl_next=SLOTB;
-  #define ROT() do{sl_cur=sl_next;sl_next=(sl_next==(NSLOT-1)*SLOTB)?0:sl_next+SLOTB;}while(0)
-  #define ENDW(tt) do{ if((tt)+3<NT){WAIT_BAR(3);} else if((tt)+2<NT){WAIT_BAR(2);} else {WAIT_BAR(0);} }while(0)
-  typedef __attribute__((address_space(3))) char* lds_wptr; typedef __attribute__((address_space(3))) u32x4 lds_u32x4;
+  DMA_K(0,0);DMA_V(0,0);DMA_K(1,1);
+  int c0=0,c1=1,c2=2;
+  #define ROT3() do{ const int x_=c0; c0=c1; c1=c2; c2=x_; }while(0)
+  #define PKW(P,B) cvtpk_s(P[B],P[B+1])
+  #define MX3(a,b,c) __builtin_fmaxf(__builtin_fmaxf((a),(b)),(c))
   if(roleA){
-  const lds_wptr pwr0=(lds_wptr)shm+LDS_P+wa*4096+lane*16;
-  bf16x8 qr[4];
-  #pragma unroll
-  for(int d0=0;d0<4;++d0)qr[d0]=*reinterpret_cast<const bf16x8*>(&Qw[(long)r32*DM+d0*16+hi*8]);
-  float mhat=0.f,l_reg=0.f;f32x16 o[2];o[0]=f32x16{};o[1]=f32x16{};f32x16 negm=f32x16{};asm volatile("":"+v"(negm));
-  const int qrel=wa*QBLK+r32;
-  #define CMASK(P0,P1,t) do{int jb_=(t)-(NT-2); if(jb_>=0)cmask(P0,P1,jb_,qrel,hi);}while(0)
-  bool resc=false;
-  #define START(P0,P1) do{ const float rm=rowmax(P0,P1); resc=false; \
-    { const float dl=rm; mhat=fadd_s(mhat,dl); \
-      _Pragma("unroll") for(int r=0;r<16;++r){P0[r]=fsub_s(P0[r],dl);P1[r]=fsub_s(P1[r],dl);} \
-      _Pragma("unroll") for(int r=0;r<16;++r)negm[r]=-mhat; asm volatile("":"+v"(negm)); } \
-    _Pragma("unroll") for(int r=0;r<16;++r)P0[r]=__builtin_amdgcn_exp2f(P0[r]); }while(0)
-  #define RESC() do{ if(resc){ asm volatile("s_waitcnt lgkmcnt(0)":::"memory"); \
-      _Pragma("unroll") for(int d_=0;d_<2;++d_) _Pragma("unroll") for(int r=0;r<16;++r)o[d_][r]*=wsf[crow(r,hi)]; } }while(0)
-  f32x16 pA0,pA1,pB0,pB1;
-  DMA_K(2,2*SLOTB);
-  WAIT_BAR(3);
-  qkt(pA0,pA1,Kbase,qr,negm,r32,hi);asm volatile("s_nop 15\n\ts_nop 7":"+v"(pA0),"+v"(pA1));CMASK(pA0,pA1,0);
-  START(pA0,pA1);
-  _Pragma("unroll") for(int r=0;r<16;++r)pA1[r]=__builtin_amdgcn_exp2f(pA1[r]);
-  WAIT_BAR(0);
-  DMA_K(3,0);DMA_V(1);
-  ROT();
-  kload8(kf,kp0+sl_cur);
-  if(NT==2){WAIT_BAR(0);}else{WAIT_BAR(3);}
-  s16x4 vlo[8],vhi[8]; u32x4 pw0,pw1,pw2,pw3;
-  #define PKW(P,B) cvtpk_s(P[B],P[B+1])
-  #define PAF(k) __builtin_bit_cast(bf16x8,pw##k)
-  #define VFR(i) (bf16x8){vlo[i][0],vlo[i][1],vlo[i][2],vlo[i][3],vhi[i][0],vhi[i][1],vhi[i][2],vhi[i][3]}
-  #define PIN(x) asm volatile("":"+v"(x))
-  #define MX3(a,b,c) __builtin_fmaxf(__builtin_fmaxf((a),(b)),(c))
-  #define GAPA(MF,A0,A1,A2,A3,W0,W1,PW) do{ MF; sacc+=A0; sacc+=A1; sacc+=A2; sacc+=A3; PIN(sacc); W0; W1; PIN(PW); SBAR(); }while(0)
-  #define EX(v) __builtin_amdgcn_exp2f(v)
-  #define GAPB(MF,X,B) do{ MF; X[B]=EX(X[B]); X[B+1]=EX(X[B+1]); X[B+2]=EX(X[B+2]); X[B+3]=EX(X[B+3]); PIN(X); SBAR(); }while(0)
-  #define VRD(i) do{ vlo[i]=vtr(vp_+(((i)>>2)*4096+((i)&3)*1024)); vhi[i]=vtr(vp_+(((i)>>2)*4096+((i)&3)*1024+512)); }while(0)
-  #define KRD(G,j) do{ if(G){ kload2(kf,kp0+sl_next,j); SBAR(); } }while(0)
-  #define STEP(C0,C1,P0,P1,t,GK,GV,GL) do{ SBAR(); \
-    const lds_cptr vp_=vp0+VSL((t)-1); \
-    VRD(0); SBAR(); float sacc=(P0[0]+P0[1]); \
-    GAPA(C0=__builtin_amdgcn_mfma_f32_32x32x16_bf16(kf[0],qr[0],negm,0,0,0), P0[2],P0[3],P0[4],P0[5],     pw0[0]=PKW(P0,0), pw0[1]=PKW(P0,2), pw0); \
-    VRD(4); SBAR(); GAPA(C1=__builtin_amdgcn_mfma_f32_32x32x16_bf16(kf[1],qr[0],negm,0,0,0), P0[6],P0[7],P0[8],P0[9],     pw0[2]=PKW(P0,4), pw0[3]=PKW(P0,6), pw0); \
-    VRD(1); SBAR(); GAPA(C0=__builtin_amdgcn_mfma_f32_32x32x16_bf16(kf[2],qr[1],C0,0,0,0),   P0[10],P0[11],P0[12],P0[13], pw1[0]=PKW(P0,8), pw1[1]=PKW(P0,10), pw1); \
-    VRD(5); SBAR(); GAPA(C1=__builtin_amdgcn_mfma_f32_32x32x16_bf16(kf[3],qr[1],C1,0,0,0),   P0[14],P0[15],P1[0],P1[1],   pw1[2]=PKW(P0,12),pw1[3]=PKW(P0,14), pw1); \
-    VRD(2); SBAR(); GAPA(C0=__builtin_amdgcn_mfma_f32_32x32x16_bf16(kf[4],qr[2],C0,0,0,0),   P1[2],P1[3],P1[4],P1[5],     pw2[0]=PKW(P1,0), pw2[1]=PKW(P1,2), pw2); \
-    VRD(6); SBAR(); GAPA(C1=__builtin_amdgcn_mfma_f32_32x32x16_bf16(kf[5],qr[2],C1,0,0,0),   P1[6],P1[7],P1[8],P1[9],     pw2[2]=PKW(P1,4), pw2[3]=PKW(P1,6), pw2); \
-    VRD(3); SBAR(); GAPA(C0=__builtin_amdgcn_mfma_f32_32x32x16_bf16(kf[6],qr[3],C0,0,0,0),   P1[10],P1[11],P1[12],P1[13], pw3[0]=PKW(P1,8), pw3[1]=PKW(P1,10), pw3); \
-    VRD(7); SBAR(); GAPA(C1=__builtin_amdgcn_mfma_f32_32x32x16_bf16(kf[7],qr[3],C1,0,0,0),   P1[14],P1[15],0.f,0.f,       pw3[2]=PKW(P1,12),pw3[3]=PKW(P1,14), pw3); \
-    l_reg+=sacc; \
-    { const lds_wptr pp_=pwr0+((((t)-1)&1)*(NWA*4096)); *(lds_u32x4*)(pp_)=pw0; *(lds_u32x4*)(pp_+1024)=pw1; *(lds_u32x4*)(pp_+2048)=pw2; *(lds_u32x4*)(pp_+3072)=pw3; } \
-    if(GK){DMA_K((t)+3,sl_cur);} if(GV){DMA_V((t)+1);} \
-    CMASK(C0,C1,t); \
-    { float a=MX3(C0[0],C0[1],C1[0]),b=MX3(C0[2],C0[3],C1[1]); a=MX3(a,C1[2],C1[3]); \
-      _Pragma("unroll") for(int r=4;r<16;r+=4){a=MX3(a,C0[r],C0[r+1]);b=MX3(b,C0[r+2],C0[r+3]);a=MX3(a,C1[r],C1[r+1]);b=MX3(b,C1[r+2],C1[r+3]);} \
-      float rm=__builtin_fmaxf(a,b); { auto rr=__builtin_amdgcn_permlane32_swap(__float_as_uint(rm),__float_as_uint(rm),false,false); rm=__builtin_fmaxf(__uint_as_float(rr[0]),__uint_as_float(rr[1])); } \
-      resc=false; \
-      if(__builtin_expect(__any(rm>(float)THRL),0)){ const float dl=__builtin_fmaxf(rm,0.f); mhat+=dl; \
-        _Pragma("unroll") for(int r=0;r<16;++r){C0[r]-=dl;C1[r]-=dl;} \
-        _Pragma("unroll") for(int r=0;r<16;++r)negm[r]=-mhat; asm volatile("":"+v"(negm)); \
-        const float f=__builtin_amdgcn_exp2f(-dl); l_reg*=f; if(hi==0){wsf[r32]=f; wsf[64+((t)&1)*32+r32]=f;} resc=true; } \
-      if(lane==0)wsf[128+((t)&1)]=resc?1.0f:0.0f; } \
-    SBAR(); \
-    GAPB(o[0]=__builtin_amdgcn_mfma_f32_32x32x16_bf16(PAF(0),VFR(0),o[0],0,0,0), C0,0); \
-    GAPB(o[1]=__builtin_amdgcn_mfma_f32_32x32x16_bf16(PAF(0),VFR(4),o[1],0,0,0), C0,4); \
-    KRD(GL,0); GAPB(o[0]=__builtin_amdgcn_mfma_f32_32x32x16_bf16(PAF(1),VFR(1),o[0],0,0,0), C0,8); \
-    KRD(GL,1); GAPB(o[1]=__builtin_amdgcn_mfma_f32_32x32x16_bf16(PAF(1),VFR(5),o[1],0,0,0), C0,12); \
-    KRD(GL,2); GAPB(o[0]=__builtin_amdgcn_mfma_f32_32x32x16_bf16(PAF(2),VFR(2),o[0],0,0,0), C1,0); \
-    KRD(GL,3); GAPB(o[1]=__builtin_amdgcn_mfma_f32_32x32x16_bf16(PAF(2),VFR(6),o[1],0,0,0), C1,4); \
-    GAPB(o[0]=__builtin_amdgcn_mfma_f32_32x32x16_bf16(PAF(3),VFR(3),o[0],0,0,0), C1,8); \
-    GAPB(o[1]=__builtin_amdgcn_mfma_f32_32x32x16_bf16(PAF(3),VFR(7),o[1],0,0,0), C1,12); \
-    }while(0)
-  int t=1;
-  #undef CMASK
-  #define CMASK(P0,P1,t) do{}while(0)
-  for(;t+5<NT;t+=2){
-    STEP(pB0,pB1,pA0,pA1,t,true,true,true);     WAIT_BAR(3); RESC(); ROT();
-    STEP(pA0,pA1,pB0,pB1,t+1,true,true,true);   WAIT_BAR(3); RESC(); ROT();
-  }
-  #undef CMASK
-  #define CMASK(P0,P1,t) do{int jb_=(t)-(NT-2); if(jb_>=0)cmask(P0,P1,jb_,qrel,hi);}while(0)
-  for(;t+1<NT;t+=2){
-    STEP(pB0,pB1,pA0,pA1,t,(t+3<NT),(t+1<NT),(t+1<NT));       ENDW(t);   RESC(); ROT();
-    STEP(pA0,pA1,pB0,pB1,t+1,(t+4<NT),(t+2<NT),(t+2<NT));     ENDW(t+1); RESC(); ROT();
-  }
-  STEP(pB0,pB1,pA0,pA1,NT-1,false,false,false); RESC();
-  { float sacc=pB0[0]+pB0[1]; _Pragma("unroll") for(int r=2;r<16;++r)sacc+=pB0[r]; _Pragma("unroll") for(int r=0;r<16;++r)sacc+=pB1[r]; l_reg+=sacc;
-    pw0=(u32x4){PKW(pB0,0),PKW(pB0,2),PKW(pB0,4),PKW(pB0,6)};pw1=(u32x4){PKW(pB0,8),PKW(pB0,10),PKW(pB0,12),PKW(pB0,14)};pw2=(u32x4){PKW(pB1,0),PKW(pB1,2),PKW(pB1,4),PKW(pB1,6)};pw3=(u32x4){PKW(pB1,8),PKW(pB1,10),PKW(pB1,12),PKW(pB1,14)};
-    { const lds_wptr pp_=pwr0+(((NT-1)&1)*(NWA*4096)); *(lds_u32x4*)(pp_)=pw0; *(lds_u32x4*)(pp_+1024)=pw1; *(lds_u32x4*)(pp_+2048)=pw2; *(lds_u32x4*)(pp_+3072)=pw3; }
-    SBAR(); pv(o,vb0+VSL(NT-1),PAF(0),PAF(1),PAF(2),PAF(3)); }
-  #undef PKW
-  #undef PAF
-  #undef VFR
-  #undef PIN
-  #undef MX3
-  #undef GAPA
-  #undef GAPB
-  #undef EX
-  #undef VRD
-  #undef KRD
-  #undef STEP
-  {auto rr=__builtin_amdgcn_permlane32_swap(__float_as_uint(l_reg),__float_as_uint(l_reg),false,false);l_reg=__uint_as_float(rr[0])+__uint_as_float(rr[1]);}
-  if(hi==0)wsf[32+r32]=l_reg;asm volatile("s_waitcnt lgkmcnt(0)":::"memory");
-  WAIT_BAR(0);
-  float rli[16];
-  #pragma unroll
-  for(int r=0;r<16;++r)rli[r]=__builtin_amdgcn_rcpf(wsf[32+crow(r,hi)]);
-  bf16*Ow=O+(long)(q0+wa*QBLK)*DMO;
-  { bf16*stg=(bf16*)(shm+LDS_OST)+wa*2048;
+    const bf16*Qw=Q+(long)(q0+wa*(QBLK*RB))*DM;
+    bf16x8 qr[RB][4];
     #pragma unroll
-    for(int r=0;r<16;++r){const int orow=crow(r,hi);
+    for(int rb=0;rb<RB;++rb)
       #pragma unroll
-      for(int d0=0;d0<2;++d0)stg[orow*64+d0*32+r32]=__float2bfloat16(o[d0][r]*rli[r]);}
-    asm volatile("s_waitcnt lgkmcnt(0)":::"memory");
+      for(int d0=0;d0<4;++d0)qr[rb][d0]=*reinterpret_cast<const bf16x8*>(&Qw[(long)(rb*QBLK+r32)*DM+d0*16+hi*8]);
+    float mhat[RB],l_reg[RB]; f32x16 negm[RB];
     #pragma unroll
-    for(int i=0;i<4;++i){const int row=i*8+(lane>>3),ch=lane&7; const u32x4 v=*(const u32x4*)(stg+row*64+ch*8); ATTN_STORE16(Ow+(long)row*DMO+ch*8,v);} }
+    for(int rb=0;rb<RB;++rb){mhat[rb]=0.f;l_reg[rb]=0.f;negm[rb]=f32x16{};}
+    const lds_wptr pwr0=(lds_wptr)shm+LDS_P+wa*(2*RB*4096)+lane*16;
+    const lds_cptr kp0=shm3+LDS_K+hi*1024+r32*16;
+    WAIT_BAR(3);
+    for(int t=0;t<NT;++t){
+      if(t+2<NT)DMA_K(t+2,c2); if(t+1<NT)DMA_V(t+1,c1);
+      bf16x8 kf[8]; kload8(kf,kp0+c0*SLOTB); SBAR();
+      #pragma unroll
+      for(int rb=0;rb<RB;++rb){
+        f32x16 C0,C1;
+        C0=__builtin_amdgcn_mfma_f32_32x32x16_bf16(kf[0],qr[rb][0],negm[rb],0,0,0); C1=__builtin_amdgcn_mfma_f32_32x32x16_bf16(kf[1],qr[rb][0],negm[rb],0,0,0);
+        C0=__builtin_amdgcn_mfma_f32_32x32x16_bf16(kf[2],qr[rb][1],C0,0,0,0);       C1=__builtin_amdgcn_mfma_f32_32x32x16_bf16(kf[3],qr[rb][1],C1,0,0,0);
+        C0=__builtin_amdgcn_mfma_f32_32x32x16_bf16(kf[4],qr[rb][2],C0,0,0,0);       C1=__builtin_amdgcn_mfma_f32_32x32x16_bf16(kf[5],qr[rb][2],C1,0,0,0);
+        C0=__builtin_amdgcn_mfma_f32_32x32x16_bf16(kf[6],qr[rb][3],C0,0,0,0);       C1=__builtin_amdgcn_mfma_f32_32x32x16_bf16(kf[7],qr[rb][3],C1,0,0,0);
+        { const int jb_=t-(NT-4); if(jb_>=0)cmask(C0,C1,jb_,wa*(QBLK*RB)+rb*QBLK+r32,hi); }
+        float a=MX3(C0[0],C0[1],C1[0]),b=MX3(C0[2],C0[3],C1[1]); a=MX3(a,C1[2],C1[3]);
+        #pragma unroll
+        for(int r=4;r<16;r+=4){a=MX3(a,C0[r],C0[r+1]);b=MX3(b,C0[r+2],C0[r+3]);a=MX3(a,C1[r],C1[r+1]);b=MX3(b,C1[r+2],C1[r+3]);}
+        float rm=__builtin_fmaxf(a,b); { auto rr=__builtin_amdgcn_permlane32_swap(__float_as_uint(rm),__float_as_uint(rm),false,false); rm=__builtin_fmaxf(__uint_as_float(rr[0]),__uint_as_float(rr[1])); }
+        bool resc=false;
+        if(t==0 || __any(rm>(float)THRL)){
+          const float dl=(t==0)?rm:__builtin_fmaxf(rm,0.f); mhat[rb]+=dl;
+          #pragma unroll
+          for(int r=0;r<16;++r){C0[r]-=dl;C1[r]-=dl;}
+          #pragma unroll
+          for(int r=0;r<16;++r)negm[rb][r]=-mhat[rb];
+          if(t!=0){ const float f=__builtin_amdgcn_exp2f(-dl); l_reg[rb]*=f; if(hi==0)wsf[64+((t&1)*RB+rb)*32+r32]=f; resc=true; } }
+        if(lane==0)wsf[192+(t&1)*RB+rb]=resc?1.0f:0.0f;
+        #pragma unroll
+        for(int r=0;r<16;++r){C0[r]=__builtin_amdgcn_exp2f(C0[r]);C1[r]=__builtin_amdgcn_exp2f(C1[r]);}
+        { float s0=C0[0]+C0[1],s1=C1[0]+C1[1];
+          #pragma unroll
+          for(int r=2;r<16;++r){s0+=C0[r];s1+=C1[r];}
+          l_reg[rb]+=s0+s1; }
+        { const u32x4 pw0=(u32x4){PKW(C0,0),PKW(C0,2),PKW(C0,4),PKW(C0,6)},pw1=(u32x4){PKW(C0,8),PKW(C0,10),PKW(C0,12),PKW(C0,14)},pw2=(u32x4){PKW(C1,0),PKW(C1,2),PKW(C1,4),PKW(C1,6)},pw3=(u32x4){PKW(C1,8),PKW(C1,10),PKW(C1,12),PKW(C1,14)};
+          const lds_wptr pp_=pwr0+((t&1)*RB+rb)*4096; *(lds_u32x4*)(pp_)=pw0; *(lds_u32x4*)(pp_+1024)=pw1; *(lds_u32x4*)(pp_+2048)=pw2; *(lds_u32x4*)(pp_+3072)=pw3; }
+        if(t==NT-1){ auto rr=__builtin_amdgcn_permlane32_swap(__float_as_uint(l_reg[rb]),__float_as_uint(l_reg[rb]),false,false); const float lt=__uint_as_float(rr[0])+__uint_as_float(rr[1]); if(hi==0)wsf[rb*32+r32]=lt; }
+      }
+      if(t+2<NT){WAIT_BAR(3);}else if(t+1<NT){WAIT_BAR(2);}else{WAIT_BAR(0);}
+      ROT3();
+    }
   } else {
-    f32x16 o[2];o[0]=f32x16{};o[1]=f32x16{};
-    const lds_cptr prd0=shm3+LDS_P+wa*4096+lane*16;
-    #define PVB(tt) do{ const lds_cptr pp_=prd0+(((tt)&1)*(NWA*4096)); \
-      const bf16x8 a0_=*(const __attribute__((address_space(3))) bf16x8*)(pp_),a1_=*(const __attribute__((address_space(3))) bf16x8*)(pp_+1024),a2_=*(const __attribute__((address_space(3))) bf16x8*)(pp_+2048),a3_=*(const __attribute__((address_space(3))) bf16x8*)(pp_+3072); \
-      pv(o,vb0+8192+VSL(tt),a0_,a1_,a2_,a3_); }while(0)
-    #define RESCB(ts) do{ if(wsf[128+((ts)&1)]!=0.0f){ _Pragma("unroll") for(int d_=0;d_<2;++d_) _Pragma("unroll") for(int r=0;r<16;++r)o[d_][r]*=wsf[64+((ts)&1)*32+crow(r,hi)]; } }while(0)
-    #define STEPB(t,GK,GV) do{ if(GK){DMA_K((t)+3,sl_cur);} if(GV){DMA_V((t)+1);} if((t)>=2){ PVB((t)-2); RESCB((t)-1); } }while(0)
-    DMA_K(2,2*SLOTB);
+    f32x16 o[RB][4];
+    #pragma unroll
+    for(int rb=0;rb<RB;++rb){o[rb][0]=f32x16{};o[rb][1]=f32x16{};o[rb][2]=f32x16{};o[rb][3]=f32x16{};}
+    const lds_cptr prd0=shm3+LDS_P+wa*(2*RB*4096)+lane*16;
+    const lds_cptr vp0=shm3+LDS_V+((lane>>4)&1)*32+(lane&3)*8+(4*hi+((lane&15)>>2))*64;
+    #define CONSUME(tt,vs3) do{ const int par_=(tt)&1; \
+      _Pragma("unroll") for(int rb=0;rb<RB;++rb){ if(wsf[192+par_*RB+rb]!=0.0f){ _Pragma("unroll") for(int d_=0;d_<4;++d_) _Pragma("unroll") for(int r=0;r<16;++r)o[rb][d_][r]*=wsf[64+(par_*RB+rb)*32+crow(r,hi)]; } } \
+      const lds_cptr pp_=prd0+par_*(RB*4096); const lds_cptr vp_=vp0+(vs3)*VSLOTB; \
+      _Pragma("unroll") for(int h_=0;h_<2;++h_){ bf16x8 pa_[RB][2]; s16x4 vl_[8],vh_[8]; \
+        _Pragma("unroll") for(int k2_=0;k2_<2;++k2_){ const int k_=2*h_+k2_; \
+          _Pragma("unroll") for(int rb=0;rb<RB;++rb)pa_[rb][k2_]=*(const __attribute__((address_space(3))) bf16x8*)(pp_+rb*4096+k_*1024); \
+          _Pragma("unroll") for(int d_=0;d_<4;++d_){ vl_[d_*2+k2_]=vtr(vp_+(d_*4096+k_*1024)); vh_[d_*2+k2_]=vtr(vp_+(d_*4096+k_*1024+512)); } } \
+        SBAR(); \
+        _Pragma("unroll") for(int k2_=0;k2_<2;++k2_) _Pragma("unroll") for(int d_=0;d_<4;++d_){ const int i_=d_*2+k2_; const bf16x8 vf_=(bf16x8){vl_[i_][0],vl_[i_][1],vl_[i_][2],vl_[i_][3],vh_[i_][0],vh_[i_][1],vh_[i_][2],vh_[i_][3]}; \
+          _Pragma("unroll") for(int rb=0;rb<RB;++rb)o[rb][d_]=__builtin_amdgcn_mfma_f32_32x32x16_bf16(pa_[rb][k2_],vf_,o[rb][d_],0,0,0); } \
+        SBAR(); } }while(0)
     WAIT_BAR(3);
-    WAIT_BAR(0);
-    DMA_K(3,0);DMA_V(1);
-    ROT();
-    if(NT==2){WAIT_BAR(0);}else{WAIT_BAR(3);}
-    int t=1;
-    for(;t+5<NT;t+=2){
-      STEPB(t,true,true);     WAIT_BAR(3); ROT();
-      STEPB(t+1,true,true);   WAIT_BAR(3); ROT();
-    }
-    for(;t+1<NT;t+=2){
-      STEPB(t,(t+3<NT),(t+1<NT));       ENDW(t);   ROT();
-      STEPB(t+1,(t+4<NT),(t+2<NT));     ENDW(t+1); ROT();
-    }
-    STEPB(NT-1,false,false);
-    WAIT_BAR(0);
-    PVB(NT-2); RESCB(NT-1); PVB(NT-1);
-    float rli[16];
-    #pragma unroll
-    for(int r=0;r<16;++r)rli[r]=__builtin_amdgcn_rcpf(wsf[32+crow(r,hi)]);
-    bf16*Ow=O+(long)(q0+wa*QBLK)*DMO+64;
-    { bf16*stg=(bf16*)(shm+LDS_P)+wa*2048;
-      #pragma unroll
-      for(int r=0;r<16;++r){const int orow=crow(r,hi);
-        #pragma unroll
-        for(int d0=0;d0<2;++d0)stg[orow*64+d0*32+r32]=__float2bfloat16(o[d0][r]*rli[r]);}
+    for(int t=0;t<NT;++t){
+      if(t+2<NT)DMA_K(t+2,c2); if(t+1<NT)DMA_V(t+1,c1);
+      if(t>=1)CONSUME(t-1,c2);
+      if(t+2<NT){WAIT_BAR(3);}else if(t+1<NT){WAIT_BAR(2);}else{WAIT_BAR(0);}
+      ROT3();
+    }
+    CONSUME(NT-1,c2);
+    bf16*Ow=O+(long)(q0+wa*(QBLK*RB))*DMO;
+    { bf16*stg=(bf16*)(shm+LDS_P)+wa*(RB*4096);
       asm volatile("s_waitcnt lgkmcnt(0)":::"memory");
       #pragma unroll
-      for(int i=0;i<4;++i){const int row=i*8+(lane>>3),ch=lane&7; const u32x4 v=*(const u32x4*)(stg+row*64+ch*8); ATTN_STORE16(Ow+(long)row*DMO+ch*8,v);} }
-    #undef PVB
-    #undef RESCB
-    #undef STEPB
+      for(int rb=0;rb<RB;++rb){
+        #pragma unroll
+        for(int r=0;r<16;++r){const int orow=rb*32+crow(r,hi); const float rl=__builtin_amdgcn_rcpf(wsf[orow]);
+          #pragma unroll
+          for(int d0=0;d0<4;++d0)stg[orow*128+d0*32+r32]=__float2bfloat16(o[rb][d0][r]*rl);} }
+      asm volatile("s_waitcnt lgkmcnt(0)":::"memory");
+      #pragma unroll
+      for(int i=0;i<16;++i){const int row=i*4+(lane>>4),ch=lane&15; const u32x4 v=*(const u32x4*)(stg+row*128+ch*8); ATTN_STORE16(Ow+(long)row*DMO+ch*8,v);} }
+    #undef CONSUME
   }
   asm volatile("s_waitcnt lgkmcnt(0)\n\ts_barrier":::"memory");
   #undef DMA_K
   #undef DMA_V
-  #undef CMASK
-  #undef START
-  #undef RESC
-  #undef ROT
-  #undef VSL
-  #undef ENDW
+  #undef ROT3
+  #undef PKW
+  #undef MX3
 }
 constexpr int ATTN_LDS_BYTES=LDS_BYTES;
 struct AttnTensors { const bf16* Q; const bf16* K; const bf16* V; bf16* O; };
@@ -537,7 +461,7 @@
   int vcu, G, bx;
   __device__ __forceinline__ StaticOrder(int grid,int block):vcu((grid%8==0)?(block%8)*(grid/8)+block/8:block),G(grid),bx(block){}
   __device__ __forceinline__ bool next(int i,AttnUnit&u)const{
-    if(G==256){ if(i>=4)return false; const int s=vcu&31; u.hc=vcu>>5; u.qb=(i==0)?127-s:(i==1)?64+s:(i==2)?63-s:s; return true; }
+    if(G==256){ if(i>=2)return false; const int s=vcu&31; u.hc=vcu>>5; u.qb=(i==0)?63-s:s; return true; }
     const int idx=i*G+bx; if(idx>=8*NQB)return false; u.hc=idx&7; u.qb=NQB-1-(idx>>3); return true; }
 };
 template<class Sched,int THRL=8> __device__ __forceinline__ void attn_phase(char*lds,const AttnTensors&T,const Sched&S){
@@ -556,9 +480,9 @@
 constexpr size_t WS_XB = 8 * MiB;
 constexpr size_t WS_H = 40 * MiB;
 constexpr size_t WS_QKVU = 40 * MiB;
-constexpr size_t WS_OBUF = 104 * MiB;
-constexpr size_t WS_CAT = 136 * MiB;
-constexpr size_t WS_W = 168 * MiB;
+constexpr size_t WS_OBUF = 108 * MiB;
+constexpr size_t WS_CAT = 140 * MiB;
+constexpr size_t WS_W = 172 * MiB;
 constexpr size_t OFF_GU1 = 0, OFF_DN1 = 11 * MiB, OFF_IN = 16 * MiB + 512 * 1024, OFF_OUT = 20 * MiB + 512 * 1024, OFF_GU2 = 22 * MiB + 512 * 1024, OFF_DN2 = 33 * MiB + 512 * 1024, W_LAYER = 39 * MiB;
 constexpr size_t WS_END = WS_W + DEPTH * W_LAYER;
 static_assert(attn_body::ATTN_LDS_BYTES <= 147392 && (size_t)NGU * D * 2 == 11 * MiB && (size_t)D * FF * 2 == 5 * MiB + 512 * 1024 && WS_H + (size_t)M * FF * 2 <= WS_CAT && WS_ROWSS + 16 * (size_t)M * 4 <= WS_ROPE && WS_ROPE + (size_t)M * 64 * 4 <= WS_XB, "ws map");
@@ -773,13 +697,13 @@
                     const float rr = __builtin_amdgcn_rsqf(ss * (1.0f / 128.0f) + 1e-6f);
                     v4u w; w.x = pk2(o[0] * rr * gn[0], o[1] * rr * gn[1]); w.y = pk2(o[2] * rr * gn[2], o[3] * rr * gn[3]); w.z = pk2(o[4] * rr * gn[4], o[5] * rr * gn[5]); w.w = pk2(o[6] * rr * gn[6], o[7] * rr * gn[7]);
                     *(v4u*)(CAT + (size_t)m * 1024 + hd * 128 + j0) = w;
-                    const bf16* up = QKVU + (size_t)m * 2048 + 1536 + hd * 128 + j0;
+                    const bf16* up = QKVU + (size_t)m * 2112 + 1536 + hd * 128 + j0;
                     const v4u u0 = *(const v4u*)up;
                     float sm[8] = {bflo(u0.x), bfhi(u0.x), bflo(u0.y), bfhi(u0.y), bflo(u0.z), bfhi(u0.z), bflo(u0.w), bfhi(u0.w)};
                     float us[8];
 #pragma unroll
                     for (int j = 0; j < 8; ++j) us[j] = sm[j];
-                    for (int t = 1; t < win; ++t) { if (m - t >= 0) { const v4u ut = *(const v4u*)(up - (size_t)t * 2048);
+                    for (int t = 1; t < win; ++t) { if (m - t >= 0) { const v4u ut = *(const v4u*)(up - (size_t)t * 2112);
                         sm[0] += bflo(ut.x); sm[1] += bfhi(ut.x); sm[2] += bflo(ut.y); sm[3] += bfhi(ut.y); sm[4] += bflo(ut.z); sm[5] += bfhi(ut.z); sm[6] += bflo(ut.w); sm[7] += bfhi(ut.w); } }
                     const float ic = 1.0f / (float)((m + 1 < win) ? (m + 1) : win);
                     v4u d; d.x = pk2(sm[0] * ic - us[0], sm[1] * ic - us[1]); d.y = pk2(sm[2] * ic - us[2], sm[3] * ic - us[3]); d.z = pk2(sm[4] * ic - us[4], sm[5] * ic - us[5]); d.w = pk2(sm[6] * ic - us[6], sm[7] * ic - us[7]);
```

Result: faster. 5.405 ms (-2.9%).
